# Kernel optimization log

Measured on AMD Instinct MI355X. Metric: run time of the kernel, lower is better.

## Reference

```python
"""One inference step (2 trunk layers) of a hybrid chunk-causal streaming encoder.

Each layer: x += W_out [DiffAttn | mLSTM | ChunkMLP](RMSNorm(x) W_in);  x += PEER(RMSNorm(x)).
A final RMSNorm follows the stack. Two request groups share all weights:
  (i)  x_prompt (BATCH, SEQ, D_MODEL): first SEQ frames of new streams, no history.
  (ii) x_sample (DEC_BATCH, DEC_SEQ, D_MODEL): next frames of running streams with caches.

Cache / state inputs (leading DEPTH axis, then DEC_BATCH):
  cache_k          (DEPTH, DEC_BATCH, PAST_LEN, DA_HEADS, 2*DA_HEAD_DIM)  differential-attn keys [k1|k2]
  cache_v          (DEPTH, DEC_BATCH, PAST_LEN, DA_HEADS, DA_VDIM)
  state_mlstm_c    (DEPTH, DEC_BATCH, ML_HEADS, ML_HEAD_DIM, ML_HEAD_DIM)  C[key_dim, value_dim]
  state_mlstm_n    (DEPTH, DEC_BATCH, ML_HEADS, ML_HEAD_DIM)
  state_mlstm_m    (DEPTH, DEC_BATCH, ML_HEADS)                          running-max stabiliser
  state_mlstm_conv (DEPTH, DEC_BATCH, ML_CONV-1, ML_WIDTH)               last conv input rows

Returned tuple:
  y_prompt        (BATCH, SEQ, D_MODEL)
  y_sample        (DEC_BATCH, DEC_SEQ, D_MODEL)
  new_k_prompt    (DEPTH, BATCH, SEQ, DA_HEADS, 2*DA_HEAD_DIM)
  new_v_prompt    (DEPTH, BATCH, SEQ, DA_HEADS, DA_VDIM)
  new_c_prompt    (DEPTH, BATCH, ML_HEADS, ML_HEAD_DIM, ML_HEAD_DIM)
  new_n_prompt    (DEPTH, BATCH, ML_HEADS, ML_HEAD_DIM)
  new_m_prompt    (DEPTH, BATCH, ML_HEADS)
  new_conv_prompt (DEPTH, BATCH, ML_CONV-1, ML_WIDTH)
  new_k_sample    (DEPTH, DEC_BATCH, DEC_SEQ, DA_HEADS, 2*DA_HEAD_DIM)
  new_v_sample    (DEPTH, DEC_BATCH, DEC_SEQ, DA_HEADS, DA_VDIM)
  new_c_sample    (DEPTH, DEC_BATCH, ML_HEADS, ML_HEAD_DIM, ML_HEAD_DIM)
  new_n_sample    (DEPTH, DEC_BATCH, ML_HEADS, ML_HEAD_DIM)
  new_m_sample    (DEPTH, DEC_BATCH, ML_HEADS)
  new_conv_sample (DEPTH, DEC_BATCH, ML_CONV-1, ML_WIDTH)
  new_cmv_sample  (DEPTH, DEC_BATCH, DEC_SEQ, CM_WIDTH)   chunk-MLP v rows opening a new 128-chunk
"""
import math
import jax, jax.numpy as jnp
from jax import lax
import numpy as np

D_MODEL = 1024
BATCH = 4
SEQ = 4096
DEPTH = 2
DEC_BATCH = 8
DEC_SEQ = 64
PAST_LEN = 1024

CHUNK = 64
DA_HEADS = 4
DA_HEAD_DIM = 64
DA_VDIM = 2 * DA_HEAD_DIM
DA_WIDTH = DA_HEADS * DA_VDIM
ML_HEADS = 4
ML_HEAD_DIM = 64
ML_WIDTH = ML_HEADS * ML_HEAD_DIM
ML_CONV = 4
CM_GROUPS = 4
CM_WIDTH = 256
CM_GROUP_DIM = CM_WIDTH // CM_GROUPS
CM_CHUNK = 128
MIX_WIDTH = DA_WIDTH + ML_WIDTH + CM_WIDTH
SPLIT_SIZES = (DA_WIDTH, DA_WIDTH, DA_WIDTH, ML_WIDTH, ML_WIDTH, ML_WIDTH, ML_HEADS, ML_HEADS, CM_WIDTH, CM_WIDTH)
IN_WIDTH = sum(SPLIT_SIZES)
PEER_HEADS = 8
PEER_KEYS = 128
PEER_EXPERTS = PEER_KEYS * PEER_KEYS
PEER_QDIM = 256
PEER_HALF = PEER_QDIM // 2
PEER_TOPK = 16
PEER_BLOCK = 128
REL_BUCKETS = 32
REL_MAX_DIST = 128
QBLOCK = 128
EPS = 1e-6
NEG_INF = -1e30


def rmsnorm(x, g):
    xf = x.astype(jnp.float32)
    y = xf * lax.rsqrt(jnp.mean(xf * xf, axis=-1, keepdims=True) + EPS)
    return (y * g.astype(jnp.float32)).astype(x.dtype)


def split_proj(p):
    offs = [int(o) for o in np.cumsum(SPLIT_SIZES)[:-1]]
    return jnp.split(p, offs, axis=-1)


def rel_bucket(rel):
    half = REL_BUCKETS // 2
    max_exact = half // 2
    ret = jnp.where(rel > 0, half, 0)
    n = jnp.abs(rel)
    nf = jnp.maximum(n, 1).astype(jnp.float32)
    large = max_exact + (jnp.log(nf / max_exact) / math.log(REL_MAX_DIST / max_exact)
                         * (half - max_exact)).astype(jnp.int32)
    large = jnp.minimum(large, half - 1)
    return ret + jnp.where(n < max_exact, n, large)


def rel_bias(q_pos, k_pos, table):
    b = rel_bucket(k_pos[None, :] - q_pos[:, None])
    return jnp.transpose(table[b], (2, 0, 1)).astype(jnp.float32)


def diff_weights(q, k, bias, mask, lam):
    s = jnp.einsum('bqhcd,bkhcd->bhcqk', q, k).astype(jnp.float32) * (DA_HEAD_DIM ** -0.5)
    s = s + bias[None, :, None]
    if mask is not None:
        s = jnp.where(mask, s, NEG_INF)
    p = jax.nn.softmax(s, axis=-1)
    return p[:, :, 0] - lam * p[:, :, 1]


def diff_attention_prompt(q, k, v, rel_table, lam):
    B, S = q.shape[0], q.shape[1]
    nb = S // QBLOCK
    kk = k.reshape(B, S, DA_HEADS, 2, DA_HEAD_DIM)
    k_pos = jnp.arange(S)
    qb = jnp.moveaxis(q.reshape(B, nb, QBLOCK, DA_HEADS, 2, DA_HEAD_DIM), 1, 0)

    def block(args):
        qi, bi = args
        q_pos = bi * QBLOCK + jnp.arange(QBLOCK)
        mask = (k_pos[None, :] // CHUNK) <= (q_pos[:, None] // CHUNK)
        a = diff_weights(qi, kk, rel_bias(q_pos, k_pos, rel_table), mask, lam)
        return jnp.einsum('bhqk,bkhv->bqhv', a.astype(v.dtype), v)

    o = lax.map(block, (qb, jnp.arange(nb)))
    return jnp.moveaxis(o, 0, 1).reshape(B, S, DA_HEADS, DA_VDIM)


def diff_attention_step(q, k_all, v_all, rel_table, lam, past_len):
    B, L = q.shape[0], q.shape[1]
    K = k_all.shape[1]
    kk = k_all.reshape(B, K, DA_HEADS, 2, DA_HEAD_DIM)
    q_pos = past_len + jnp.arange(L)
    k_pos = jnp.arange(K)
    a = diff_weights(q, kk, rel_bias(q_pos, k_pos, rel_table), None, lam)
    return jnp.einsum('bhqk,bkhv->bqhv', a.astype(v_all.dtype), v_all)


def causal_conv(x, prev, w, b):
    L = x.shape[1]
    xp = jnp.concatenate([prev, x], axis=1)
    y = b
    for i in range(ML_CONV):
        y = y + xp[:, i:i + L] * w[i]
    return y, xp[:, xp.shape[1] - (ML_CONV - 1):]


def mlstm_chunk(state, inp):
    C, n, m = state
    q, k, v, ig, lf = inp
    L = q.shape[2]
    F = jnp.cumsum(lf, axis=-1)
    causal = jnp.tril(jnp.ones((L, L), dtype=bool))
    D = jnp.where(causal, F[..., :, None] - F[..., None, :] + ig[..., None, :], NEG_INF)
    inter = F + m[..., None]
    m_t = jnp.maximum(inter, jnp.max(D, axis=-1))
    Sw = jnp.einsum('bhtd,bhsd->bhts', q, k) * jnp.exp(D - m_t[..., None])
    iw = jnp.exp(inter - m_t)
    num = jnp.einsum('bhts,bhsv->bhtv', Sw, v) + iw[..., None] * jnp.einsum('bhtd,bhdv->bhtv', q, C)
    den = jnp.sum(Sw, axis=-1) + iw * jnp.einsum('bhtd,bhd->bht', q, n)
    h = num / jnp.maximum(jnp.abs(den), jnp.exp(-m_t))[..., None]
    FL = F[..., -1]
    tail = FL[..., None] - F + ig
    m_new = jnp.maximum(FL + m, jnp.max(tail, axis=-1))
    wc = jnp.exp(FL + m - m_new)
    ws = jnp.exp(tail - m_new[..., None])
    C_new = wc[..., None, None] * C + jnp.einsum('bhs,bhsd,bhsv->bhdv', ws, k, v)
    n_new = wc[..., None] * n + jnp.einsum('bhs,bhsd->bhd', ws, k)
    return (C_new, n_new, m_new), h


def peer(x2d, w_q, sub_keys, u_tab, v_tab):
    T = x2d.shape[0]
    Tp = ((T + PEER_BLOCK - 1) // PEER_BLOCK) * PEER_BLOCK
    xb = jnp.pad(x2d, ((0, Tp - T), (0, 0))).reshape(Tp // PEER_BLOCK, PEER_BLOCK, D_MODEL)
    keys = sub_keys.astype(jnp.float32)

    def block(xi):
        q = (xi @ w_q).astype(jnp.float32).reshape(PEER_BLOCK, PEER_HEADS, PEER_QDIM)
        q = q * lax.rsqrt(jnp.mean(q * q, axis=-1, keepdims=True) + EPS)
        q = q.reshape(PEER_BLOCK, PEER_HEADS, 2, PEER_HALF)
        s = jnp.einsum('thcd,hckd->thck', q, keys)
        v1, i1 = lax.top_k(s[:, :, 0], PEER_TOPK)
        v2, i2 = lax.top_k(s[:, :, 1], PEER_TOPK)
        cand = (v1[..., :, None] + v2[..., None, :]).reshape(PEER_BLOCK, PEER_HEADS, PEER_TOPK * PEER_TOPK)
        vs, ci = lax.top_k(cand, PEER_TOPK)
        e = (jnp.take_along_axis(i1, ci // PEER_TOPK, axis=-1) * PEER_KEYS
             + jnp.take_along_axis(i2, ci % PEER_TOPK, axis=-1))
        g = jax.nn.softmax(vs, axis=-1)
        act = jax.nn.gelu(jnp.einsum('thkd,td->thk', u_tab[e], xi).astype(jnp.float32), approximate=False)
        return jnp.einsum('thk,thkd->td', (g * act).astype(v_tab.dtype), v_tab[e])

    y = lax.map(block, xb).reshape(Tp, D_MODEL)
    return y[:T]


def layer(x, past, l, rel_table, norm1_g, w_in, da_lambda, da_subln_g, ml_conv_w, ml_conv_b,
          ml_wq, ml_wk, ml_gate_b, ml_norm_g, ml_skip, cm_norm_g, cm_ws, cm_b, w_out,
          norm2_g, peer_wq, peer_keys, peer_u, peer_v):
    B, L = x.shape[0], x.shape[1]
    f32 = jnp.float32
    lam_init = 0.8 - 0.6 * math.exp(-0.3 * l)
    xn = rmsnorm(x, norm1_g)
    qa, ka, va, mc, mv, mo, mi, mf, cu, cv = split_proj(xn @ w_in)

    q = qa.reshape(B, L, DA_HEADS, 2, DA_HEAD_DIM)
    k_rows = ka.reshape(B, L, DA_HEADS, 2 * DA_HEAD_DIM)
    v_rows = va.reshape(B, L, DA_HEADS, DA_VDIM)
    lp = da_lambda.astype(f32)
    lam = jnp.exp(jnp.sum(lp[0] * lp[1])) - jnp.exp(jnp.sum(lp[2] * lp[3])) + lam_init
    if past is None:
        o_da = diff_attention_prompt(q, k_rows, v_rows, rel_table, lam)
    else:
        past_k, past_v = past[0], past[1]
        k_all = jnp.concatenate([past_k, k_rows], axis=1)
        v_all = jnp.concatenate([past_v, v_rows], axis=1)
        o_da = diff_attention_step(q, k_all, v_all, rel_table, lam, past_k.shape[1])
    o_da = (rmsnorm(o_da, da_subln_g) * (1.0 - lam_init)).reshape(B, L, DA_WIDTH)

    prev = jnp.zeros((B, ML_CONV - 1, ML_WIDTH), x.dtype) if past is None else past[5]
    cc, conv_new = causal_conv(mc, prev, ml_conv_w, ml_conv_b)
    cc = jax.nn.silu(cc)
    cch = cc.reshape(B, L, ML_HEADS, ML_HEAD_DIM)
    qm = jnp.einsum('blhd,hde->bhle', cch, ml_wq).astype(f32)
    km = jnp.einsum('blhd,hde->bhle', cch, ml_wk).astype(f32) * (ML_HEAD_DIM ** -0.5)
    vm = jnp.transpose(mv.reshape(B, L, ML_HEADS, ML_HEAD_DIM), (0, 2, 1, 3)).astype(f32)
    ig = jnp.transpose((mi + ml_gate_b[0]).astype(f32), (0, 2, 1))
    lf = jax.nn.log_sigmoid(jnp.transpose((mf + ml_gate_b[1]).astype(f32), (0, 2, 1)))
    if past is None:
        nc = L // CHUNK
        state0 = (jnp.zeros((B, ML_HEADS, ML_HEAD_DIM, ML_HEAD_DIM), f32),
                  jnp.zeros((B, ML_HEADS, ML_HEAD_DIM), f32),
                  jnp.zeros((B, ML_HEADS), f32))

        def to_chunks(t):
            return jnp.moveaxis(t.reshape(t.shape[:2] + (nc, CHUNK) + t.shape[3:]), 2, 0)

        (C_new, n_new, m_new), hs = lax.scan(
            mlstm_chunk, state0,
            (to_chunks(qm), to_chunks(km), to_chunks(vm), to_chunks(ig), to_chunks(lf)))
        h = jnp.moveaxis(hs, 0, 2).reshape(B, ML_HEADS, L, ML_HEAD_DIM)
    else:
        (C_new, n_new, m_new), h = mlstm_chunk(
            (past[2].astype(f32), past[3].astype(f32), past[4].astype(f32)), (qm, km, vm, ig, lf))
    h = jnp.transpose(h, (0, 2, 1, 3))
    hn = rmsnorm(h, ml_norm_g.reshape(ML_HEADS, ML_HEAD_DIM)).reshape(B, L, ML_WIDTH).astype(x.dtype)
    o_ml = (hn + ml_skip * cc) * jax.nn.sigmoid(mo)

    u = jax.nn.gelu(cu, approximate=False)
    vcm = rmsnorm(jax.nn.gelu(cv, approximate=False), cm_norm_g)
    ws = cm_ws * jnp.tril(jnp.ones((CM_CHUNK, CM_CHUNK), cm_ws.dtype))
    vg = vcm.reshape(B, L, CM_GROUPS, CM_GROUP_DIM)
    if past is None:
        nchunk = L // CM_CHUNK
        vgc = vg.reshape(B, nchunk, CM_CHUNK, CM_GROUPS, CM_GROUP_DIM)
        mixed = jnp.einsum('gts,bnsgd->bntgd', ws, vgc) + cm_b.T[None, None, :, :, None]
        mixed = mixed.reshape(B, L, CM_WIDTH)
    else:
        mixed = jnp.einsum('gts,bsgd->btgd', ws[:, :L, :L], vg) + cm_b[:, :L].T[None, :, :, None]
        mixed = mixed.reshape(B, L, CM_WIDTH)
    o_cm = u * mixed

    x = x + jnp.concatenate([o_da, o_ml, o_cm], axis=-1) @ w_out
    xn2 = rmsnorm(x, norm2_g).reshape(B * L, D_MODEL)
    x = x + peer(xn2, peer_wq, peer_keys, peer_u, peer_v).reshape(B, L, D_MODEL)
    if past is None:
        return x, (k_rows, v_rows, C_new, n_new, m_new, conv_new)
    return x, (k_rows, v_rows, C_new, n_new, m_new, conv_new, vcm)


def setup_inputs(seed: int = 0) -> dict:
    key = jax.random.key(seed)
    ks = jax.random.split(key, 32)
    nrm = jax.random.normal
    f32 = jnp.float32
    fb = jnp.linspace(3.0, 6.0, ML_HEADS, dtype=f32)
    gate_b = jnp.stack([0.1 * nrm(ks[12], (DEPTH, ML_HEADS), f32),
                        fb[None, :] + 0.1 * nrm(ks[13], (DEPTH, ML_HEADS), f32)], axis=1)
    return {
        "x_prompt": nrm(ks[0], (BATCH, SEQ, D_MODEL), f32),
        "x_sample": nrm(ks[1], (DEC_BATCH, DEC_SEQ, D_MODEL), f32),
        "cache_k": nrm(ks[2], (DEPTH, DEC_BATCH, PAST_LEN, DA_HEADS, 2 * DA_HEAD_DIM), f32),
        "cache_v": nrm(ks[3], (DEPTH, DEC_BATCH, PAST_LEN, DA_HEADS, DA_VDIM), f32),
        "state_mlstm_c": 0.3 * nrm(ks[4], (DEPTH, DEC_BATCH, ML_HEADS, ML_HEAD_DIM, ML_HEAD_DIM), f32),
        "state_mlstm_n": 0.3 * nrm(ks[5], (DEPTH, DEC_BATCH, ML_HEADS, ML_HEAD_DIM), f32),
        "state_mlstm_m": 0.5 * nrm(ks[6], (DEPTH, DEC_BATCH, ML_HEADS), f32),
        "state_mlstm_conv": nrm(ks[7], (DEPTH, DEC_BATCH, ML_CONV - 1, ML_WIDTH), f32),
        "norm1_g": 1.0 + 0.1 * nrm(ks[8], (DEPTH, D_MODEL), f32),
        "w_in": nrm(ks[9], (DEPTH, D_MODEL, IN_WIDTH), f32) * D_MODEL ** -0.5,
        "da_lambda": 0.1 * nrm(ks[10], (DEPTH, 4, DA_HEAD_DIM), f32),
        "da_subln_g": 1.0 + 0.1 * nrm(ks[11], (DEPTH, DA_VDIM), f32),
        "rel_bias_table": 0.5 * nrm(ks[14], (REL_BUCKETS, DA_HEADS), f32),
        "ml_conv_w": nrm(ks[15], (DEPTH, ML_CONV, ML_WIDTH), f32) * ML_CONV ** -0.5,
        "ml_conv_b": 0.05 * nrm(ks[16], (DEPTH, ML_WIDTH), f32),
        "ml_wq": nrm(ks[17], (DEPTH, ML_HEADS, ML_HEAD_DIM, ML_HEAD_DIM), f32) * ML_HEAD_DIM ** -0.5,
        "ml_wk": nrm(ks[18], (DEPTH, ML_HEADS, ML_HEAD_DIM, ML_HEAD_DIM), f32) * ML_HEAD_DIM ** -0.5,
        "ml_gate_b": gate_b,
        "ml_norm_g": 1.0 + 0.1 * nrm(ks[19], (DEPTH, ML_WIDTH), f32),
        "ml_skip": 1.0 + 0.1 * nrm(ks[20], (DEPTH, ML_WIDTH), f32),
        "cm_norm_g": 1.0 + 0.1 * nrm(ks[21], (DEPTH, CM_WIDTH), f32),
        "cm_ws": nrm(ks[22], (DEPTH, CM_GROUPS, CM_CHUNK, CM_CHUNK), f32) * CM_CHUNK ** -0.5,
        "cm_b": 1.0 + 0.1 * nrm(ks[23], (DEPTH, CM_GROUPS, CM_CHUNK), f32),
        "w_out": nrm(ks[24], (DEPTH, MIX_WIDTH, D_MODEL), f32) * MIX_WIDTH ** -0.5,
        "norm2_g": 1.0 + 0.1 * nrm(ks[25], (DEPTH, D_MODEL), f32),
        "peer_wq": nrm(ks[26], (DEPTH, D_MODEL, PEER_HEADS * PEER_QDIM), f32) * D_MODEL ** -0.5,
        "peer_keys": nrm(ks[27], (DEPTH, PEER_HEADS, 2, PEER_KEYS, PEER_HALF), f32) * PEER_HALF ** -0.5,
        "peer_u": nrm(ks[28], (DEPTH, PEER_EXPERTS, D_MODEL), f32) * D_MODEL ** -0.5,
        "peer_v": 0.1 * nrm(ks[29], (DEPTH, PEER_EXPERTS, D_MODEL), f32),
        "final_g": 1.0 + 0.1 * nrm(ks[30], (D_MODEL,), f32),
    }


def reference(x_prompt, x_sample, cache_k, cache_v, state_mlstm_c, state_mlstm_n, state_mlstm_m,
              state_mlstm_conv, norm1_g, w_in, da_lambda, da_subln_g, rel_bias_table, ml_conv_w,
              ml_conv_b, ml_wq, ml_wk, ml_gate_b, ml_norm_g, ml_skip, cm_norm_g, cm_ws, cm_b,
              w_out, norm2_g, peer_wq, peer_keys, peer_u, peer_v, final_g):
    hp, hs = x_prompt, x_sample
    st_p, st_s = [], []
    for l in range(DEPTH):
        lw = (norm1_g[l], w_in[l], da_lambda[l], da_subln_g[l], ml_conv_w[l], ml_conv_b[l],
              ml_wq[l], ml_wk[l], ml_gate_b[l], ml_norm_g[l], ml_skip[l], cm_norm_g[l], cm_ws[l],
              cm_b[l], w_out[l], norm2_g[l], peer_wq[l], peer_keys[l], peer_u[l], peer_v[l])
        hp, sp = layer(hp, None, l, rel_bias_table, *lw)
        past = (cache_k[l], cache_v[l], state_mlstm_c[l], state_mlstm_n[l], state_mlstm_m[l],
                state_mlstm_conv[l])
        hs, ss = layer(hs, past, l, rel_bias_table, *lw)
        st_p.append(sp)
        st_s.append(ss)
    y_prompt = rmsnorm(hp, final_g)
    y_sample = rmsnorm(hs, final_g)
    new_k_prompt = jnp.stack([s[0] for s in st_p])
    new_v_prompt = jnp.stack([s[1] for s in st_p])
    new_c_prompt = jnp.stack([s[2] for s in st_p])
    new_n_prompt = jnp.stack([s[3] for s in st_p])
    new_m_prompt = jnp.stack([s[4] for s in st_p])
    new_conv_prompt = jnp.stack([s[5] for s in st_p])
    new_k_sample = jnp.stack([s[0] for s in st_s])
    new_v_sample = jnp.stack([s[1] for s in st_s])
    new_c_sample = jnp.stack([s[2] for s in st_s])
    new_n_sample = jnp.stack([s[3] for s in st_s])
    new_m_sample = jnp.stack([s[4] for s in st_s])
    new_conv_sample = jnp.stack([s[5] for s in st_s])
    new_cmv_sample = jnp.stack([s[6] for s in st_s])
    return (y_prompt, y_sample, new_k_prompt, new_v_prompt, new_c_prompt, new_n_prompt, new_m_prompt,
            new_conv_prompt, new_k_sample, new_v_sample, new_c_sample, new_n_sample, new_m_sample,
            new_conv_sample, new_cmv_sample)
```

## Files before the change

### kernel.hip

```cpp
#include <hip/hip_runtime.h>
#include <hip/hip_cooperative_groups.h>
#include <cstdio>
#include <cstdint>

namespace cg = cooperative_groups;

typedef unsigned short bf16_t;
typedef __attribute__((ext_vector_type(8))) __bf16 bf16x8;
typedef __attribute__((ext_vector_type(2))) __bf16 bf16x2;
typedef __attribute__((ext_vector_type(16))) float f32x16;
typedef __attribute__((ext_vector_type(2))) float f32x2;

#define D_MODEL 1024
#define NTOK 16896
#define NPROMPT 16384
#define SEQ 4096
#define NIN 2816
#define EPS 1e-6f
#define LOG2E 1.4426950408889634f
#define SKEYS 1088
#define NCU_UNITS 1056

constexpr size_t O_Y_P = 0;
constexpr size_t O_Y_S = O_Y_P + 16777216;
constexpr size_t O_K_P = O_Y_S + 524288;
constexpr size_t O_V_P = O_K_P + 16777216;
constexpr size_t O_C_P = O_V_P + 16777216;
constexpr size_t O_N_P = O_C_P + 131072;
constexpr size_t O_M_P = O_N_P + 2048;
constexpr size_t O_CONV_P = O_M_P + 32;
constexpr size_t O_K_S = O_CONV_P + 6144;
constexpr size_t O_V_S = O_K_S + 524288;
constexpr size_t O_C_S = O_V_S + 524288;
constexpr size_t O_N_S = O_C_S + 262144;
constexpr size_t O_M_S = O_N_S + 4096;
constexpr size_t O_CONV_S = O_M_S + 64;
constexpr size_t O_CMV_S = O_CONV_S + 12288;

constexpr size_t al256(size_t v) { return (v + 255) / 256 * 256; }
constexpr int SP_st_c = 0;
constexpr int SP_st_n = 262144;
constexpr int SP_st_m = 266240;
constexpr int SP_st_conv = 266304;
constexpr int SP_norm1_g = 278592;
constexpr int SP_da_subln_g = 280640;
constexpr int SP_ml_conv_w = 280896;
constexpr int SP_ml_conv_b = 282944;
constexpr int SP_ml_wq = 283456;
constexpr int SP_ml_wk = 316224;
constexpr int SP_ml_gate_b = 348992;
constexpr int SP_ml_norm_g = 349056;
constexpr int SP_ml_skip = 349568;
constexpr int SP_cm_norm_g = 350080;
constexpr int SP_cm_ws = 350592;
constexpr int SP_cm_b = 481664;
constexpr int SP_norm2_g = 482688;
constexpr int SP_final_g = 484736;
constexpr int SP_TOTAL = 485760;
constexpr size_t WS_bar = 0;
constexpr size_t WS_lam = al256(WS_bar + 16384);
constexpr size_t WS_lut = al256(WS_lam + (256));
constexpr size_t WS_sp = al256(WS_lut + (4*256*4));
constexpr size_t WS_wt_in = al256(WS_sp + (SP_TOTAL*4));
constexpr size_t WS_wg = al256(WS_wt_in + ((size_t)2*NIN*1024*2));
constexpr size_t WS_wt_out = al256(WS_wg + ((size_t)2*8*1024*4));
constexpr size_t WS_wt_pq = al256(WS_wt_out + ((size_t)2*1024*1024*2));
constexpr size_t WS_keysb = al256(WS_wt_pq + ((size_t)2*2048*1024*2));
constexpr size_t WS_ub8 = al256(WS_keysb + ((size_t)2*16*128*128*2));
constexpr size_t WS_vb8 = al256(WS_ub8 + ((size_t)2*16384*1024));
constexpr size_t WS_us = al256(WS_vb8 + ((size_t)2*16384*1024));
constexpr size_t WS_vs = al256(WS_us + ((size_t)2*16384*4));
constexpr size_t WS_Kbs = al256(WS_vs + ((size_t)2*16384*4));
constexpr size_t WS_Vts = al256(WS_Kbs + ((size_t)2*8*SKEYS*512*2));
constexpr size_t WS_x = al256(WS_Vts + ((size_t)2*8*4*128*SKEYS*2));
constexpr size_t WS_xn = al256(WS_x + ((size_t)NTOK*1024*4));
constexpr size_t WS_R0 = al256(WS_xn + ((size_t)NTOK*1024*2));
constexpr size_t WS_R0x = WS_R0;
constexpr size_t WS_Qb = al256(WS_R0x + (0));
constexpr size_t WS_Kb = al256(WS_Qb + ((size_t)NTOK*512*2));
constexpr size_t WS_Vt = al256(WS_Kb + ((size_t)NPROMPT*512*2));
constexpr size_t WS_P5 = al256(WS_Vt + ((size_t)16*128*SEQ*2));
constexpr size_t WS_ig = al256(WS_P5 + ((size_t)NTOK*1280*4));
constexpr size_t WS_lf = al256(WS_ig + ((size_t)NTOK*4*4));
constexpr size_t WS_Fc = al256(WS_lf + ((size_t)NTOK*4*4));
constexpr size_t WS_cc = al256(WS_Fc + ((size_t)NTOK*4*4));
constexpr size_t WS_qm = al256(WS_cc + ((size_t)NTOK*256*4));
constexpr size_t WS_km = al256(WS_qm + ((size_t)NTOK*256*4));
constexpr size_t WS_mst = al256(WS_km + ((size_t)NTOK*256*4));
constexpr size_t WS_mnx = al256(WS_mst + (NCU_UNITS*4));
constexpr size_t WS_wcs = al256(WS_mnx + (NCU_UNITS*4));
constexpr size_t WS_FLs = al256(WS_wcs + (NCU_UNITS*4));
constexpr size_t WS_mxt = al256(WS_FLs + (NCU_UNITS*4));
constexpr size_t WS_U = al256(WS_mxt + (NCU_UNITS*4));
constexpr size_t WS_un = al256(WS_U + ((size_t)NCU_UNITS*4096*4));
constexpr size_t WS_Cst = al256(WS_un + ((size_t)NCU_UNITS*64*4));
constexpr size_t WS_nst = al256(WS_Cst + ((size_t)NCU_UNITS*4096*4));
constexpr size_t WS_END_MIXER = al256(WS_nst + ((size_t)NCU_UNITS*64*4));
constexpr size_t WS_qp = al256(WS_R0x + (0));
constexpr size_t WS_sc = al256(WS_qp + ((size_t)NTOK*2048*2));
constexpr size_t WS_eidx = al256(WS_sc + ((size_t)NTOK*2048*4));
constexpr size_t WS_egate = al256(WS_eidx + ((size_t)NTOK*128*4));
constexpr size_t WS_esu = al256(WS_egate + ((size_t)NTOK*128*4));
constexpr size_t WS_ssp = al256(WS_esu + ((size_t)NTOK*128*4));
constexpr size_t WS_END_PEER = al256(WS_ssp + ((size_t)NTOK*32*4));
constexpr size_t WS_NEED = WS_END_MIXER > WS_END_PEER ? WS_END_MIXER : WS_END_PEER;

struct Params {
  const float* in[30];
  float* out;
  char* ws;
  __device__ __forceinline__ const float* x_prompt() const { return in[0]; }
  __device__ __forceinline__ const float* x_sample() const { return in[1]; }
  __device__ __forceinline__ const float* cache_k() const { return in[2]; }
  __device__ __forceinline__ const float* cache_v() const { return in[3]; }
  __device__ __forceinline__ const float* w_in() const { return in[9]; }
  __device__ __forceinline__ const float* da_lambda() const { return in[10]; }
  __device__ __forceinline__ const float* rel_table() const { return in[12]; }
  __device__ __forceinline__ const float* w_out() const { return in[23]; }
  __device__ __forceinline__ const float* peer_wq() const { return in[25]; }
  __device__ __forceinline__ const float* peer_keys() const { return in[26]; }
  __device__ __forceinline__ const float* peer_u() const { return in[27]; }
  __device__ __forceinline__ const float* peer_v() const { return in[28]; }
  __device__ __forceinline__ const float* st_c() const { return reinterpret_cast<const float*>(ws + WS_sp) + SP_st_c; }
  __device__ __forceinline__ const float* st_n() const { return reinterpret_cast<const float*>(ws + WS_sp) + SP_st_n; }
  __device__ __forceinline__ const float* st_m() const { return reinterpret_cast<const float*>(ws + WS_sp) + SP_st_m; }
  __device__ __forceinline__ const float* st_conv() const { return reinterpret_cast<const float*>(ws + WS_sp) + SP_st_conv; }
  __device__ __forceinline__ const float* norm1_g() const { return reinterpret_cast<const float*>(ws + WS_sp) + SP_norm1_g; }
  __device__ __forceinline__ const float* da_subln_g() const { return reinterpret_cast<const float*>(ws + WS_sp) + SP_da_subln_g; }
  __device__ __forceinline__ const float* ml_conv_w() const { return reinterpret_cast<const float*>(ws + WS_sp) + SP_ml_conv_w; }
  __device__ __forceinline__ const float* ml_conv_b() const { return reinterpret_cast<const float*>(ws + WS_sp) + SP_ml_conv_b; }
  __device__ __forceinline__ const float* ml_wq() const { return reinterpret_cast<const float*>(ws + WS_sp) + SP_ml_wq; }
  __device__ __forceinline__ const float* ml_wk() const { return reinterpret_cast<const float*>(ws + WS_sp) + SP_ml_wk; }
  __device__ __forceinline__ const float* ml_gate_b() const { return reinterpret_cast<const float*>(ws + WS_sp) + SP_ml_gate_b; }
  __device__ __forceinline__ const float* ml_norm_g() const { return reinterpret_cast<const float*>(ws + WS_sp) + SP_ml_norm_g; }
  __device__ __forceinline__ const float* ml_skip() const { return reinterpret_cast<const float*>(ws + WS_sp) + SP_ml_skip; }
  __device__ __forceinline__ const float* cm_norm_g() const { return reinterpret_cast<const float*>(ws + WS_sp) + SP_cm_norm_g; }
  __device__ __forceinline__ const float* cm_ws() const { return reinterpret_cast<const float*>(ws + WS_sp) + SP_cm_ws; }
  __device__ __forceinline__ const float* cm_b() const { return reinterpret_cast<const float*>(ws + WS_sp) + SP_cm_b; }
  __device__ __forceinline__ const float* norm2_g() const { return reinterpret_cast<const float*>(ws + WS_sp) + SP_norm2_g; }
  __device__ __forceinline__ const float* final_g() const { return reinterpret_cast<const float*>(ws + WS_sp) + SP_final_g; }
  __device__ __forceinline__ float* lam() const { return reinterpret_cast<float*>(ws + WS_lam); }
  __device__ __forceinline__ float* lut() const { return reinterpret_cast<float*>(ws + WS_lut); }
  __device__ __forceinline__ float* sp() const { return reinterpret_cast<float*>(ws + WS_sp); }
  __device__ __forceinline__ bf16_t* wt_in() const { return reinterpret_cast<bf16_t*>(ws + WS_wt_in); }
  __device__ __forceinline__ float* wg() const { return reinterpret_cast<float*>(ws + WS_wg); }
  __device__ __forceinline__ bf16_t* wt_out() const { return reinterpret_cast<bf16_t*>(ws + WS_wt_out); }
  __device__ __forceinline__ bf16_t* wt_pq() const { return reinterpret_cast<bf16_t*>(ws + WS_wt_pq); }
  __device__ __forceinline__ bf16_t* keysb() const { return reinterpret_cast<bf16_t*>(ws + WS_keysb); }
  __device__ __forceinline__ unsigned char* ub8() const { return reinterpret_cast<unsigned char*>(ws + WS_ub8); }
  __device__ __forceinline__ unsigned char* vb8() const { return reinterpret_cast<unsigned char*>(ws + WS_vb8); }
  __device__ __forceinline__ float* us() const { return reinterpret_cast<float*>(ws + WS_us); }
  __device__ __forceinline__ float* vs() const { return reinterpret_cast<float*>(ws + WS_vs); }
  __device__ __forceinline__ bf16_t* Kbs() const { return reinterpret_cast<bf16_t*>(ws + WS_Kbs); }
  __device__ __forceinline__ bf16_t* Vts() const { return reinterpret_cast<bf16_t*>(ws + WS_Vts); }
  __device__ __forceinline__ float* x() const { return reinterpret_cast<float*>(ws + WS_x); }
  __device__ __forceinline__ bf16_t* xn() const { return reinterpret_cast<bf16_t*>(ws + WS_xn); }
  __device__ __forceinline__ bf16_t* Qb() const { return reinterpret_cast<bf16_t*>(ws + WS_Qb); }
  __device__ __forceinline__ bf16_t* Kb() const { return reinterpret_cast<bf16_t*>(ws + WS_Kb); }
  __device__ __forceinline__ bf16_t* Vt() const { return reinterpret_cast<bf16_t*>(ws + WS_Vt); }
  __device__ __forceinline__ float* P5() const { return reinterpret_cast<float*>(ws + WS_P5); }
  __device__ __forceinline__ float* ig() const { return reinterpret_cast<float*>(ws + WS_ig); }
  __device__ __forceinline__ float* lf() const { return reinterpret_cast<float*>(ws + WS_lf); }
  __device__ __forceinline__ float* Fc() const { return reinterpret_cast<float*>(ws + WS_Fc); }
  __device__ __forceinline__ float* cc() const { return reinterpret_cast<float*>(ws + WS_cc); }
  __device__ __forceinline__ float* qm() const { return reinterpret_cast<float*>(ws + WS_qm); }
  __device__ __forceinline__ float* km() const { return reinterpret_cast<float*>(ws + WS_km); }
  __device__ __forceinline__ float* mst() const { return reinterpret_cast<float*>(ws + WS_mst); }
  __device__ __forceinline__ float* mnx() const { return reinterpret_cast<float*>(ws + WS_mnx); }
  __device__ __forceinline__ float* wcs() const { return reinterpret_cast<float*>(ws + WS_wcs); }
  __device__ __forceinline__ float* FLs() const { return reinterpret_cast<float*>(ws + WS_FLs); }
  __device__ __forceinline__ float* mxt() const { return reinterpret_cast<float*>(ws + WS_mxt); }
  __device__ __forceinline__ float* U() const { return reinterpret_cast<float*>(ws + WS_U); }
  __device__ __forceinline__ float* un() const { return reinterpret_cast<float*>(ws + WS_un); }
  __device__ __forceinline__ float* Cst() const { return reinterpret_cast<float*>(ws + WS_Cst); }
  __device__ __forceinline__ float* nst() const { return reinterpret_cast<float*>(ws + WS_nst); }
  __device__ __forceinline__ bf16_t* qp() const { return reinterpret_cast<bf16_t*>(ws + WS_qp); }
  __device__ __forceinline__ float* sc() const { return reinterpret_cast<float*>(ws + WS_sc); }
  __device__ __forceinline__ int* eidx() const { return reinterpret_cast<int*>(ws + WS_eidx); }
  __device__ __forceinline__ float* egate() const { return reinterpret_cast<float*>(ws + WS_egate); }
  __device__ __forceinline__ float* esu() const { return reinterpret_cast<float*>(ws + WS_esu); }
  __device__ __forceinline__ float* ssp() const { return reinterpret_cast<float*>(ws + WS_ssp); }
  __device__ __forceinline__ int* tl() const { return reinterpret_cast<int*>(ws + WS_sc); }
};

__device__ __forceinline__ unsigned pack2(float a, float b) {
  f32x2 v = {a, b};
  bf16x2 r = __builtin_convertvector(v, bf16x2);
  return *reinterpret_cast<unsigned*>(&r);
}
__device__ __forceinline__ bf16_t f2bf(float a) { return (bf16_t)(pack2(a, 0.f) & 0xFFFFu); }
__device__ __forceinline__ float bf_lo(unsigned u) { return __uint_as_float(u << 16); }
__device__ __forceinline__ float bf_hi(unsigned u) { return __uint_as_float(u & 0xFFFF0000u); }
__device__ __forceinline__ float gelu_exact(float x) { return 0.5f * x * (1.f + erff(x * 0.70710678118654752f)); }
__device__ __forceinline__ float sigmoidf_(float x) { return 1.f / (1.f + __expf(-x)); }
template <int CTRL>
__device__ __forceinline__ float dpp_f(float v) {
  return __builtin_bit_cast(float, __builtin_amdgcn_update_dpp(0, __builtin_bit_cast(int, v), CTRL, 0xf, 0xf, true));
}
__device__ __forceinline__ float swap16_sum(float x) {
  auto s = __builtin_amdgcn_permlane16_swap(__float_as_uint(x), __float_as_uint(x), false, false);
  return __uint_as_float(s[0]) + __uint_as_float(s[1]);
}
__device__ __forceinline__ float swap32_sum(float x) {
  auto s = __builtin_amdgcn_permlane32_swap(__float_as_uint(x), __float_as_uint(x), false, false);
  return __uint_as_float(s[0]) + __uint_as_float(s[1]);
}
__device__ __forceinline__ float swap16_max(float x) {
  auto s = __builtin_amdgcn_permlane16_swap(__float_as_uint(x), __float_as_uint(x), false, false);
  return fmaxf(__uint_as_float(s[0]), __uint_as_float(s[1]));
}
__device__ __forceinline__ float swap32_max(float x) {
  auto s = __builtin_amdgcn_permlane32_swap(__float_as_uint(x), __float_as_uint(x), false, false);
  return fmaxf(__uint_as_float(s[0]), __uint_as_float(s[1]));
}
__device__ __forceinline__ float row16_sum(float v) {
  v += dpp_f<0xB1>(v); v += dpp_f<0x4E>(v); v += dpp_f<0x141>(v); v += dpp_f<0x140>(v);
  return v;
}
__device__ __forceinline__ float row16_max(float v) {
  v = fmaxf(v, dpp_f<0xB1>(v)); v = fmaxf(v, dpp_f<0x4E>(v)); v = fmaxf(v, dpp_f<0x141>(v)); v = fmaxf(v, dpp_f<0x140>(v));
  return v;
}
__device__ __forceinline__ float wave_sum(float v) { return swap32_sum(swap16_sum(row16_sum(v))); }
__device__ __forceinline__ float wave_max(float v) { return swap32_max(swap16_max(row16_max(v))); }
__device__ __forceinline__ const float* xrow_in(const Params& p, int l, int t) {
  if (l == 0) return (t < NPROMPT) ? p.x_prompt() + (size_t)t * D_MODEL : p.x_sample() + (size_t)(t - NPROMPT) * D_MODEL;
  return p.x() + (size_t)t * D_MODEL;
}
__device__ __forceinline__ bf16x8 as_bf16x8(uint4 v) { return *reinterpret_cast<bf16x8*>(&v); }

__device__ __forceinline__ int tid_opaque() { int t = threadIdx.x; asm volatile("" : "+v"(t)); return t; }
__device__ __forceinline__ int sgpr_opaque(int v) { asm volatile("" : "+s"(v)); return v; }
__device__ __forceinline__ int bid_opaque(int v) { asm volatile("" : "+s"(v)); __builtin_assume(v >= 0); __builtin_assume(v < 1024); return v; }
__device__ __forceinline__ int nblk_opaque(int v) { asm volatile("" : "+s"(v)); __builtin_assume(v >= 1); __builtin_assume(v <= 1024); return v; }
#define LAS __attribute__((address_space(3)))
#ifndef PROBE
#define PROBE 0
#endif
#define SMEM_BYTES 73728

__device__ __forceinline__ void transpose_tile(const float* __restrict__ src, int lds, bf16_t* __restrict__ dst, int K, int n0, int k0,
                               int gate_skip, float* tile  ) {
  const int tid = tid_opaque();
  const int c = tid & 63, r0 = tid >> 6;
  int n = n0 + c;
  int col = n + ((gate_skip && n >= 2304) ? 8 : 0);
#pragma unroll 4
  for (int j = 0; j < 16; ++j) {
    int r = r0 + 4 * j;
    tile[r * 65 + c] = src[(size_t)(k0 + r) * lds + col];
  }
  __syncthreads();
  const int nn = tid >> 2, kg = (tid & 3) * 16;
  unsigned w[8];
#pragma unroll
  for (int j = 0; j < 8; ++j) w[j] = pack2(tile[(kg + 2 * j) * 65 + nn], tile[(kg + 2 * j + 1) * 65 + nn]);
  uint4* d = reinterpret_cast<uint4*>(dst + (size_t)(n0 + nn) * K + k0 + kg);
  d[0] = make_uint4(w[0], w[1], w[2], w[3]);
  d[1] = make_uint4(w[4], w[5], w[6], w[7]);
  __syncthreads();
}

__device__ __forceinline__ int rel_bucket_dev(int rel) {
  int ret = rel > 0 ? 16 : 0;
  int n = rel < 0 ? -rel : rel;
  int b;
  if (n < 8) b = n;
  else if (n < 12) b = 8;
  else if (n < 16) b = 9;
  else if (n < 23) b = 10;
  else if (n < 32) b = 11;
  else if (n < 46) b = 12;
  else if (n < 64) b = 13;
  else if (n < 91) b = 14;
  else b = 15;
  return ret + b;
}

__device__ __forceinline__ void ph_prep(const Params& p, char* smem, int bid, int nblk) {
  const int tid = tid_opaque();
  float* tile = reinterpret_cast<float*>(smem);
  for (int u = bid; u < 2 * 1472; u += nblk) {
    int l = u / 1472, r = u % 1472;
    if (r < 704) {
      int nt = r / 16, kt = r % 16;
      transpose_tile(p.w_in() + (size_t)l * 1024 * 2824, 2824, p.wt_in() + (size_t)l * NIN * 1024, 1024, nt * 64, kt * 64, 1, tile);
    } else if (r < 960) {
      r -= 704; int nt = r / 16, kt = r % 16;
      transpose_tile(p.w_out() + (size_t)l * 1024 * 1024, 1024, p.wt_out() + (size_t)l * 1024 * 1024, 1024, nt * 64, kt * 64, 0, tile);
    } else {
      r -= 960; int nt = r / 16, kt = r % 16;
      transpose_tile(p.peer_wq() + (size_t)l * 1024 * 2048, 2048, p.wt_pq() + (size_t)l * 2048 * 1024, 1024, nt * 64, kt * 64, 0, tile);
    }
  }
  for (int u = bid; u < 1024; u += nblk) {
    int kt = u & 15, h = (u >> 4) & 3, b = (u >> 6) & 7, l = u >> 9;
    const float* src = p.cache_v() + (((size_t)(l * 8 + b) * 1024 + kt * 64) * 4 + h) * 128;
    {
      int c = tid & 127, r0 = tid >> 7;
      for (int j = 0; j < 32; ++j) { int r = r0 + 2 * j; tile[r * 129 + c] = src[(size_t)r * 512 + c]; }
    }
    __syncthreads();
    {
      int dv = tid >> 1, half = tid & 1;
      bf16_t* dst = p.Vts() + ((size_t)((l * 8 + b) * 4 + h) * 128 + dv) * SKEYS + kt * 64 + half * 32;
      unsigned w[16];
#pragma unroll
      for (int j = 0; j < 16; ++j) {
        int pos0 = half * 32 + 2 * j;
        int blk = (pos0 >> 2) & 3;
        int oblk = (blk == 1) ? 2 : (blk == 2 ? 1 : blk);
        int key0 = (pos0 & ~15) + oblk * 4 + (pos0 & 3);
        w[j] = pack2(tile[key0 * 129 + dv], tile[(key0 + 1) * 129 + dv]);
      }
      uint4* d4 = reinterpret_cast<uint4*>(dst);
      d4[0] = make_uint4(w[0], w[1], w[2], w[3]);
      d4[1] = make_uint4(w[4], w[5], w[6], w[7]);
      d4[2] = make_uint4(w[8], w[9], w[10], w[11]);
      d4[3] = make_uint4(w[12], w[13], w[14], w[15]);
    }
    __syncthreads();
  }
  const size_t gtid = (size_t)bid * 256 + tid, gsz = (size_t)nblk * 256;
  {
    const int lane = tid & 63, wv = tid >> 6;
    for (int r = bid * 4 + wv; r < 2 * 32768; r += nblk * 4) {
      const int tab = r >> 15, row = r & 32767;
      const float* src = (tab == 0 ? p.peer_u() : p.peer_v()) + (size_t)row * 1024 + lane * 16;
      float4 f0 = reinterpret_cast<const float4*>(src)[0], f1 = reinterpret_cast<const float4*>(src)[1];
      float4 f2 = reinterpret_cast<const float4*>(src)[2], f3 = reinterpret_cast<const float4*>(src)[3];
      float am = fmaxf(fmaxf(fmaxf(fabsf(f0.x), fabsf(f0.y)), fmaxf(fabsf(f0.z), fabsf(f0.w))),
                       fmaxf(fmaxf(fabsf(f1.x), fabsf(f1.y)), fmaxf(fabsf(f1.z), fabsf(f1.w))));
      am = fmaxf(am, fmaxf(fmaxf(fmaxf(fabsf(f2.x), fabsf(f2.y)), fmaxf(fabsf(f2.z), fabsf(f2.w))),
                           fmaxf(fmaxf(fabsf(f3.x), fabsf(f3.y)), fmaxf(fabsf(f3.z), fabsf(f3.w)))));
      am = wave_max(am);
      const float sc = am > 0.f ? 224.f / am : 1.f;
      int w0 = 0, w1 = 0, w2 = 0, w3 = 0;
      w0 = __builtin_amdgcn_cvt_pk_fp8_f32(f0.x * sc, f0.y * sc, w0, false); w0 = __builtin_amdgcn_cvt_pk_fp8_f32(f0.z * sc, f0.w * sc, w0, true);
      w1 = __builtin_amdgcn_cvt_pk_fp8_f32(f1.x * sc, f1.y * sc, w1, false); w1 = __builtin_amdgcn_cvt_pk_fp8_f32(f1.z * sc, f1.w * sc, w1, true);
      w2 = __builtin_amdgcn_cvt_pk_fp8_f32(f2.x * sc, f2.y * sc, w2, false); w2 = __builtin_amdgcn_cvt_pk_fp8_f32(f2.z * sc, f2.w * sc, w2, true);
      w3 = __builtin_amdgcn_cvt_pk_fp8_f32(f3.x * sc, f3.y * sc, w3, false); w3 = __builtin_amdgcn_cvt_pk_fp8_f32(f3.z * sc, f3.w * sc, w3, true);
      unsigned char* dst = (tab == 0 ? p.ub8() : p.vb8()) + (size_t)row * 1024 + lane * 16;
      *reinterpret_cast<uint4*>(dst) = make_uint4((unsigned)w0, (unsigned)w1, (unsigned)w2, (unsigned)w3);
      if (lane == 0) (tab == 0 ? p.us() : p.vs())[row] = am > 0.f ? am * (1.f / 224.f) : 1.f;
    }
  }
  {
    const size_t n8 = (size_t)2 * 16 * 128 * 128 / 8;
    for (size_t i = gtid; i < n8; i += gsz) {
      float4 a = reinterpret_cast<const float4*>(p.peer_keys())[2 * i], b = reinterpret_cast<const float4*>(p.peer_keys())[2 * i + 1];
      reinterpret_cast<uint4*>(p.keysb())[i] = make_uint4(pack2(a.x, a.y), pack2(a.z, a.w), pack2(b.x, b.y), pack2(b.z, b.w));
    }
  }
  {
    const size_t n8 = (size_t)2 * 8 * 1024 * 512 / 8;
    for (size_t i = gtid; i < n8; i += gsz) {
      size_t e = i * 8;
      size_t lb = e / (1024 * 512), rem = e % (1024 * 512);
      float4 a = reinterpret_cast<const float4*>(p.cache_k())[2 * i], b = reinterpret_cast<const float4*>(p.cache_k())[2 * i + 1];
      *reinterpret_cast<uint4*>(p.Kbs() + lb * (SKEYS * 512) + rem) = make_uint4(pack2(a.x, a.y), pack2(a.z, a.w), pack2(b.x, b.y), pack2(b.z, b.w));
    }
  }
  for (size_t i = gtid; i < 2 * 8 * 1024; i += gsz) {
    int l = (int)(i / 8192), r = (int)(i % 8192), g = r / 1024, k = r % 1024;
    p.wg()[i] = p.w_in()[((size_t)l * 1024 + k) * 2824 + 2304 + g];
  }
  {
    float* sp = reinterpret_cast<float*>(p.ws + WS_sp);
    for (size_t i = gtid; i < 262144; i += gsz) sp[SP_st_c + i] = p.in[4][i];
    for (size_t i = gtid; i < 4096; i += gsz) sp[SP_st_n + i] = p.in[5][i];
    for (size_t i = gtid; i < 64; i += gsz) sp[SP_st_m + i] = p.in[6][i];
    for (size_t i = gtid; i < 12288; i += gsz) sp[SP_st_conv + i] = p.in[7][i];
    for (size_t i = gtid; i < 2048; i += gsz) sp[SP_norm1_g + i] = p.in[8][i];
    for (size_t i = gtid; i < 256; i += gsz) sp[SP_da_subln_g + i] = p.in[11][i];
    for (size_t i = gtid; i < 2048; i += gsz) sp[SP_ml_conv_w + i] = p.in[13][i];
    for (size_t i = gtid; i < 512; i += gsz) sp[SP_ml_conv_b + i] = p.in[14][i];
    for (size_t i = gtid; i < 32768; i += gsz) sp[SP_ml_wq + i] = p.in[15][i];
    for (size_t i = gtid; i < 32768; i += gsz) sp[SP_ml_wk + i] = p.in[16][i];
    for (size_t i = gtid; i < 16; i += gsz) sp[SP_ml_gate_b + i] = p.in[17][i];
    for (size_t i = gtid; i < 512; i += gsz) sp[SP_ml_norm_g + i] = p.in[18][i];
    for (size_t i = gtid; i < 512; i += gsz) sp[SP_ml_skip + i] = p.in[19][i];
    for (size_t i = gtid; i < 512; i += gsz) sp[SP_cm_norm_g + i] = p.in[20][i];
    for (size_t i = gtid; i < 131072; i += gsz) sp[SP_cm_ws + i] = p.in[21][i];
    for (size_t i = gtid; i < 1024; i += gsz) sp[SP_cm_b + i] = p.in[22][i];
    for (size_t i = gtid; i < 2048; i += gsz) sp[SP_norm2_g + i] = p.in[24][i];
    for (size_t i = gtid; i < 1024; i += gsz) sp[SP_final_g + i] = p.in[29][i];
  }
  if (bid == 0) {
    for (int i = tid; i < 4 * 256; i += 256) {
      int h = i >> 8, j = i & 255;
      int rel = j - 191; if (rel > 63) rel = 63;
      p.lut()[i] = p.rel_table()[rel_bucket_dev(rel) * 4 + h] * LOG2E;
    }
    if (tid < 2) {
      const float* lp = p.da_lambda() + tid * 256;
      float s01 = 0.f, s23 = 0.f;
      for (int d = 0; d < 64; ++d) { s01 += lp[d] * lp[64 + d]; s23 += lp[128 + d] * lp[192 + d]; }
      float lam_init = 0.8f - 0.6f * expf(-0.3f * (float)tid);
      p.lam()[tid] = expf(s01) - expf(s23) + lam_init;
    }
  }
}

template <int MODE>
__device__ __forceinline__ void ph_rmsnorm(const Params& p, int l, int bid, int nblk) {
  const int lane = tid_opaque() & 63, w = tid_opaque() >> 6;
  const float* g = (MODE == 0) ? p.norm1_g() + l * 1024 : (MODE == 1 ? p.norm2_g() + l * 1024 : p.final_g());
  float4 gv[4];
#pragma unroll
  for (int j = 0; j < 4; ++j) gv[j] = reinterpret_cast<const float4*>(g)[lane + 64 * j];
  for (int t = bid * 4 + w; t < NTOK; t += nblk * 4) {
    const float* xr = (MODE == 0) ? xrow_in(p, l, t) : p.x() + (size_t)t * 1024;
    float4 xv[4];
    float ss = 0.f;
#pragma unroll
    for (int j = 0; j < 4; ++j) {
      xv[j] = reinterpret_cast<const float4*>(xr)[lane + 64 * j];
      ss += xv[j].x * xv[j].x + xv[j].y * xv[j].y + xv[j].z * xv[j].z + xv[j].w * xv[j].w;
    }
    ss = wave_sum(ss);
    float r = rsqrtf(ss * (1.f / 1024.f) + EPS);
#pragma unroll
    for (int j = 0; j < 4; ++j) {
      xv[j].x *= r * gv[j].x; xv[j].y *= r * gv[j].y; xv[j].z *= r * gv[j].z; xv[j].w *= r * gv[j].w;
    }
    if (MODE == 2) {
      float* o = (t < NPROMPT) ? p.out + O_Y_P + (size_t)t * 1024 : p.out + O_Y_S + (size_t)(t - NPROMPT) * 1024;
#pragma unroll
      for (int j = 0; j < 4; ++j) reinterpret_cast<float4*>(o)[lane + 64 * j] = xv[j];
    } else {
      uint2* o = reinterpret_cast<uint2*>(p.xn() + (size_t)t * 1024);
#pragma unroll
      for (int j = 0; j < 4; ++j) o[lane + 64 * j] = make_uint2(pack2(xv[j].x, xv[j].y), pack2(xv[j].z, xv[j].w));
    }
    if (MODE == 0) {
      float pre[8];
#pragma unroll
      for (int i = 0; i < 8; ++i) {
        const float4* wr = reinterpret_cast<const float4*>(p.wg() + ((size_t)l * 8 + i) * 1024);
        float s = 0.f;
#pragma unroll
        for (int j = 0; j < 4; ++j) {
          float4 wv = wr[lane + 64 * j];
          s += xv[j].x * wv.x + xv[j].y * wv.y + xv[j].z * wv.z + xv[j].w * wv.w;
        }
        pre[i] = wave_sum(s);
      }
      if (lane < 4) {
        float a = pre[0]; a = lane == 1 ? pre[1] : a; a = lane == 2 ? pre[2] : a; a = lane == 3 ? pre[3] : a;
        float f = pre[4]; f = lane == 1 ? pre[5] : f; f = lane == 2 ? pre[6] : f; f = lane == 3 ? pre[7] : f;
        p.ig()[(size_t)t * 4 + lane] = a + p.ml_gate_b()[l * 8 + lane];
        float z = f + p.ml_gate_b()[l * 8 + 4 + lane];
        p.lf()[(size_t)t * 4 + lane] = fminf(z, 0.f) - log1pf(expf(-fabsf(z)));
      }
    }
  }
}

__device__ __forceinline__ int mono_key(float v) { int b = __float_as_int(v); return b ^ ((b >> 31) & 0x7FFFFFFF); }
__device__ __forceinline__ float mono_val(int k) { int b = k ^ ((k >> 31) & 0x7FFFFFFF); return __int_as_float(b); }

__device__ __forceinline__ int med3i(int a, int b, int c) { return max(min(a, b), min(max(a, b), c)); }
#define INS16(L, kv)                                                          \
  {                                                                           \
    const int _v = (kv);                                                      \
    _Pragma("unroll") for (int _j = 15; _j >= 1; --_j) L[_j] = med3i(L[_j - 1], L[_j], _v); \
    L[0] = max(L[0], _v);                                                     \
  }


enum { EPI_WIN = 0, EPI_WOUT = 1, EPI_PQ = 2, EPI_SC = 3 };

template <int EPI>
__device__ __forceinline__ void gemm_store(const Params& p, int l, int t, int n, float v) {
  if (EPI == EPI_WOUT) {
    const float* xi = xrow_in(p, l, t);
    p.x()[(size_t)t * 1024 + n] = xi[n] + v;
  } else if (EPI == EPI_PQ) {
    p.qp()[(size_t)t * 2048 + n] = f2bf(v);
  } else if (EPI == EPI_SC) {
    p.sc()[(size_t)t * 2048 + n] = v;
  }
}

template <int EPI>
__device__ __forceinline__ void ph_gemm(const Params& p, int l, char* smem, int bid, int nblk) {
  constexpr int NT = (EPI == EPI_WIN) ? 22 : (EPI == EPI_WOUT ? 8 : 16);
  constexpr int MT = NTOK / 128;
  constexpr int K = (EPI == EPI_SC) ? 128 : 1024;
  constexpr int NK = K / 64;
  const bf16_t* A; int lda; const bf16_t* Bt; int ldb;
  if (EPI == EPI_WIN) { A = p.xn(); lda = 1024; Bt = p.wt_in() + (size_t)l * NIN * 1024; ldb = 1024; }
  else if (EPI == EPI_WOUT) { A = p.xn(); lda = 1024; Bt = p.wt_out() + (size_t)l * 1024 * 1024; ldb = 1024; }
  else if (EPI == EPI_PQ) { A = p.xn(); lda = 1024; Bt = p.wt_pq() + (size_t)l * 2048 * 1024; ldb = 1024; }
  else { A = p.qp(); lda = 2048; Bt = p.keysb() + (size_t)l * 16 * 128 * 128; ldb = 128; }

  const int tid = tid_opaque(), lane = tid & 63, w = tid >> 6;
  const int wm = w >> 1, wn = w & 1, lr = lane & 31, lh = lane >> 5;
  char* sA = smem;
  char* sB = smem + 32768;
  const int ld_c = tid & 7, ld_r = tid >> 3;

  const int nx = nblk >> 3;
  constexpr int FG = MT / 8, LR = MT % 8;
  for (int rnd = 0;; ++rnd) {
    const int q = (nblk & 7) ? rnd * nblk + bid : rnd * nblk + (bid & 7) * nx + (bid >> 3);
    if (q >= MT * NT) break;
    int mt, nt;
    if (q < FG * 8 * NT) { const int mg = q / (8 * NT), rem = q % (8 * NT); nt = rem >> 3; mt = mg * 8 + (rem & 7); }
    else { const int q2 = q - FG * 8 * NT; nt = q2 / (LR > 0 ? LR : 1); mt = FG * 8 + q2 % (LR > 0 ? LR : 1); }
    const bf16_t* Ag = A + (size_t)(mt * 128) * lda + ((EPI == EPI_SC) ? nt * 128 : 0);
    const bf16_t* Bg = Bt + (size_t)(nt * 128) * ldb;
    f32x16 acc[2][2];
#pragma unroll
    for (int i = 0; i < 2; ++i)
#pragma unroll
      for (int j = 0; j < 2; ++j)
#pragma unroll
        for (int r = 0; r < 16; ++r) acc[i][j][r] = 0.f;

    const int g_row = w * 32 + (lane >> 3);
    const int g_pc = lane & 7;
    const bf16_t* Ath = Ag + (size_t)g_row * lda;
    const bf16_t* Bth = Bg + (size_t)g_row * ldb;
#define GEMM_STAGE(KT, BUF)                                                                                          \
  _Pragma("unroll") for (int j = 0; j < 4; ++j) {                                                                    \
    const int row = g_row + 8 * j;                                                                                   \
    const int cch = g_pc ^ ((row >> 1) & 7);                                                                         \
    __builtin_amdgcn_global_load_lds((const unsigned*)(Ath + (size_t)(8 * j) * lda + (KT) * 64 + cch * 8),           \
                                     (LAS unsigned*)(sA + (BUF) * 16384 + (w * 4 + j) * 1024 + lane * 16), 16, 0, 0); \
    __builtin_amdgcn_global_load_lds((const unsigned*)(Bth + (size_t)(8 * j) * ldb + (KT) * 64 + cch * 8),           \
                                     (LAS unsigned*)(sB + (BUF) * 16384 + (w * 4 + j) * 1024 + lane * 16), 16, 0, 0); \
  }
    GEMM_STAGE(0, 0)
    __syncthreads();
    for (int kt = 0; kt < NK; ++kt) {
      const int buf = kt & 1;
      if (kt + 1 < NK) { GEMM_STAGE(kt + 1, buf ^ 1) }
      const char* cA = sA + buf * 16384;
      const char* cB = sB + buf * 16384;
#pragma unroll
      for (int ks = 0; ks < 4; ++ks) {
        bf16x8 af[2], bfr[2];
#pragma unroll
        for (int i = 0; i < 2; ++i) {
          int row = wm * 64 + i * 32 + lr; int pc = (ks * 2 + lh) ^ ((row >> 1) & 7);
          af[i] = as_bf16x8(*reinterpret_cast<const uint4*>(cA + row * 128 + pc * 16));
        }
#pragma unroll
        for (int j = 0; j < 2; ++j) {
          int row = wn * 64 + j * 32 + lr; int pc = (ks * 2 + lh) ^ ((row >> 1) & 7);
          bfr[j] = as_bf16x8(*reinterpret_cast<const uint4*>(cB + row * 128 + pc * 16));
        }
#pragma unroll
        for (int i = 0; i < 2; ++i)
#pragma unroll
          for (int j = 0; j < 2; ++j)
            acc[i][j] = __builtin_amdgcn_mfma_f32_32x32x16_bf16(af[i], bfr[j], acc[i][j], 0, 0, 0);
      }
      __syncthreads();
    }
    if (EPI == EPI_PQ) {
      int lane_q = lane; asm volatile("" : "+v"(lane_q));
      const int lr = lane_q & 31, lh = lane_q >> 5;
      char* sA2 = smem;
      char* sB2 = smem + 32768;
      const bf16_t* kg = p.keysb() + ((size_t)l * 16 + nt) * 128 * 128;
#pragma unroll
      for (int jj = 0; jj < 8; ++jj) {
        const int I = w * 8 + jj;
        const int row = I * 4 + (lane_q >> 4);
        const int cch = (lane_q & 15) ^ (row & 15);
        __builtin_amdgcn_global_load_lds((const unsigned*)(kg + (size_t)row * 128 + cch * 8),
                                         (LAS unsigned*)(sB2 + I * 1024 + lane_q * 16), 16, 0, 0);
      }
#pragma unroll
      for (int i = 0; i < 2; ++i) {
        float rs[16];
#pragma unroll
        for (int r = 0; r < 16; ++r) rs[r] = 0.f;
#pragma unroll
        for (int j = 0; j < 2; ++j) {
          const int n = wn * 64 + j * 32 + lr;
#pragma unroll
          for (int r = 0; r < 16; ++r) {
            const int row = wm * 64 + i * 32 + (r & 3) + 8 * (r >> 2) + 4 * lh;
            const float v = acc[i][j][r];
            rs[r] += v * v;
            *reinterpret_cast<bf16_t*>(sA2 + row * 256 + (((n >> 3) ^ (row & 15)) * 16) + (n & 7) * 2) = f2bf(v);
          }
        }
#pragma unroll
        for (int r = 0; r < 16; ++r) {
          const float s = swap16_sum(row16_sum(rs[r]));
          if (lr == 0) {
            const int t = mt * 128 + wm * 64 + i * 32 + (r & 3) + 8 * (r >> 2) + 4 * lh;
            p.ssp()[(size_t)t * 32 + nt * 2 + wn] = s;
          }
        }
      }
      __syncthreads();
      f32x16 sc2[2][2];
#pragma unroll
      for (int i = 0; i < 2; ++i)
#pragma unroll
        for (int j = 0; j < 2; ++j)
#pragma unroll
          for (int r = 0; r < 16; ++r) sc2[i][j][r] = 0.f;
#pragma unroll
      for (int ks = 0; ks < 8; ++ks) {
        bf16x8 af[2], bfr[2];
#pragma unroll
        for (int i = 0; i < 2; ++i) {
          const int row = wm * 64 + i * 32 + lr;
          af[i] = as_bf16x8(*reinterpret_cast<const uint4*>(sA2 + row * 256 + (((ks * 2 + lh) ^ (row & 15)) * 16)));
        }
#pragma unroll
        for (int j = 0; j < 2; ++j) {
          const int row = wn * 64 + j * 32 + lr;
          bfr[j] = as_bf16x8(*reinterpret_cast<const uint4*>(sB2 + row * 256 + (((ks * 2 + lh) ^ (row & 15)) * 16)));
        }
#pragma unroll
        for (int i = 0; i < 2; ++i)
#pragma unroll
          for (int j = 0; j < 2; ++j)
            sc2[i][j] = __builtin_amdgcn_mfma_f32_32x32x16_bf16(af[i], bfr[j], sc2[i][j], 0, 0, 0);
      }
      __syncthreads();
      float* sS = reinterpret_cast<float*>(smem);
#pragma unroll
      for (int i = 0; i < 2; ++i)
#pragma unroll
        for (int j = 0; j < 2; ++j)
#pragma unroll
          for (int r = 0; r < 16; ++r) {
            const int row = wm * 64 + i * 32 + (r & 3) + 8 * (r >> 2) + 4 * lh;
            sS[row * 129 + wn * 64 + j * 32 + lr] = sc2[i][j][r];
          }
      __syncthreads();
      {
        int tq = tid; asm volatile("" : "+v"(tq));
        const int tk = tq & 127, hl = tq >> 7;
        int L[16];
#pragma unroll
        for (int j = 0; j < 16; ++j) L[j] = (int)0x80000000;
        const float* srow = sS + tk * 129 + hl * 64;
#pragma unroll 4
        for (int s = 0; s < 64; ++s) {
          const int key = (mono_key(srow[s]) & ~127) | (127 - (hl * 64 + s));
          INS16(L, key)
        }
        int4* dst = reinterpret_cast<int4*>(p.tl() + (((size_t)(mt * 128 + tk) * 16 + nt) * 2 + hl) * 16);
        dst[0] = make_int4(L[0], L[1], L[2], L[3]); dst[1] = make_int4(L[4], L[5], L[6], L[7]);
        dst[2] = make_int4(L[8], L[9], L[10], L[11]); dst[3] = make_int4(L[12], L[13], L[14], L[15]);
      }
      __syncthreads();
    } else if (EPI != EPI_WIN) {
#pragma unroll
      for (int i = 0; i < 2; ++i)
#pragma unroll
        for (int j = 0; j < 2; ++j)
#pragma unroll
          for (int r = 0; r < 16; ++r) {
            int t = mt * 128 + wm * 64 + i * 32 + (r & 3) + 8 * (r >> 2) + 4 * lh;
            int n = nt * 128 + wn * 64 + j * 32 + lr;
            gemm_store<EPI>(p, l, t, n, acc[i][j][r]);
          }
    } else {
      const int seg = nt >> 2;
#pragma unroll
      for (int i = 0; i < 2; ++i)
#pragma unroll
        for (int j = 0; j < 2; ++j) {
          const int n = nt * 128 + wn * 64 + j * 32 + lr;
          if (nt < 4) {
#pragma unroll
            for (int r = 0; r < 16; ++r) {
              int t = mt * 128 + wm * 64 + i * 32 + (r & 3) + 8 * (r >> 2) + 4 * lh;
              p.Qb()[(size_t)t * 512 + n] = f2bf(acc[i][j][r] * (0.125f * LOG2E));
            }
          } else if (nt < 8) {
            const int n2 = n - 512;
#pragma unroll
            for (int r = 0; r < 16; ++r) {
              int t = mt * 128 + wm * 64 + i * 32 + (r & 3) + 8 * (r >> 2) + 4 * lh;
              float v = acc[i][j][r];
              if (t < NPROMPT) {
                p.out[O_K_P + (size_t)l * (4 * 4096 * 512) + (size_t)t * 512 + n2] = v;
                p.Kb()[(size_t)t * 512 + n2] = f2bf(v);
              } else {
                int ts = t - NPROMPT, b = ts >> 6, ii = ts & 63;
                p.out[O_K_S + (size_t)l * (8 * 64 * 512) + (size_t)ts * 512 + n2] = v;
                p.Kbs()[((size_t)(l * 8 + b) * SKEYS + 1024 + ii) * 512 + n2] = f2bf(v);
              }
            }
          } else if (nt < 12) {
            const int n2 = n - 1024, h = n2 >> 7, dv = n2 & 127;
#pragma unroll
            for (int rg = 0; rg < 4; ++rg) {
              int tb = mt * 128 + wm * 64 + i * 32 + 8 * rg + 4 * lh;
              float v0 = acc[i][j][rg * 4 + 0], v1 = acc[i][j][rg * 4 + 1], v2 = acc[i][j][rg * 4 + 2], v3 = acc[i][j][rg * 4 + 3];
              uint2 pk = make_uint2(pack2(v0, v1), pack2(v2, v3));
              int posblk = 2 * lh + (rg & 1);
              if (tb < NPROMPT) {
                float* o = p.out + O_V_P + (size_t)l * (4 * 4096 * 512) + (size_t)tb * 512 + n2;
                o[0] = v0; o[512] = v1; o[1024] = v2; o[1536] = v3;
                int b = tb >> 12, s = tb & 4095;
                int pos = (s & ~15) + posblk * 4;
                *reinterpret_cast<uint2*>(p.Vt() + ((size_t)(b * 4 + h) * 128 + dv) * SEQ + pos) = pk;
              } else {
                int ts = tb - NPROMPT, b = ts >> 6, ii = ts & 63;
                float* o = p.out + O_V_S + (size_t)l * (8 * 64 * 512) + (size_t)ts * 512 + n2;
                o[0] = v0; o[512] = v1; o[1024] = v2; o[1536] = v3;
                int pos = 1024 + (ii & ~15) + posblk * 4;
                *reinterpret_cast<uint2*>(p.Vts() + ((size_t)((l * 8 + b) * 4 + h) * 128 + dv) * SKEYS + pos) = pk;
              }
            }
          } else {
            const int n2 = n - 1536;
            const bool act = (n >= 2304);
#pragma unroll
            for (int r = 0; r < 16; ++r) {
              int t = mt * 128 + wm * 64 + i * 32 + (r & 3) + 8 * (r >> 2) + 4 * lh;
              float v = acc[i][j][r];
              if (act) v = gelu_exact(v);
              p.P5()[(size_t)t * 1280 + n2] = v;
            }
          }
        }
      (void)seg;
    }
  }
}

struct WorkQ { unsigned* cnt; volatile int* slot; };
__device__ __forceinline__ int wq_next(const WorkQ& q) {
  __syncthreads();
  if (threadIdx.x == 0) *q.slot = (int)__hip_atomic_fetch_add(q.cnt, 1u, __ATOMIC_RELAXED, __HIP_MEMORY_SCOPE_AGENT);
  __syncthreads();
  return __builtin_amdgcn_readfirstlane(*q.slot);
}

__device__ __forceinline__ int ph_attn(const Params& p, int l, char* smem, const WorkQ& wq) {
  const int tid = tid_opaque(), lane = tid & 63, w = tid >> 6;
  const int c = w >> 1, qhalf = w & 1, lr = lane & 31, lh = lane >> 5;
  float* sLut = reinterpret_cast<float*>(smem + 65536);
  float* sO2 = reinterpret_cast<float*>(smem);
  const float lam = p.lam()[l];
  const float lam_init = 0.8f - 0.6f * expf(-0.3f * (float)l);

  int uu;
  for (uu = wq_next(wq); uu < 1056; uu = wq_next(wq)) {
    int b, h, qc, S, qrow0; const bf16_t *Kbase, *Vbase;
    bool samp = false; int u2 = uu;
    if (uu >= 752 && uu < 784) samp = true; else if (uu >= 784) u2 = uu - 32;
    if (!samp) {
      qc = 63 - (u2 >> 4); int bh = u2 & 15; b = bh >> 2; h = bh & 3; S = SEQ;
      Kbase = p.Kb() + (size_t)b * SEQ * 512 + h * 128;
      Vbase = p.Vt() + (size_t)(b * 4 + h) * 128 * SEQ;
      qrow0 = b * SEQ + qc * 64;
    } else {
      int us = uu - 752; b = us >> 2; h = us & 3; qc = 16; S = SKEYS;
      Kbase = p.Kbs() + (size_t)(l * 8 + b) * SKEYS * 512 + h * 128;
      Vbase = p.Vts() + (size_t)((l * 8 + b) * 4 + h) * 128 * SKEYS;
      qrow0 = NPROMPT + b * 64;
    }
    const int ntiles = qc + 1;
    __syncthreads();
    sLut[tid] = p.lut()[h * 256 + tid];
    if (tid < 128) sLut[256 + tid] = p.da_subln_g()[l * 128 + tid];
    bf16x8 qf[4];
    {
      const bf16_t* qrow = p.Qb() + (size_t)(qrow0 + qhalf * 32 + lr) * 512 + h * 128 + c * 64 + lh * 8;
#pragma unroll
      for (int ks = 0; ks < 4; ++ks) qf[ks] = as_bf16x8(*reinterpret_cast<const uint4*>(qrow + ks * 16));
    }
    f32x16 o[4];
#pragma unroll
    for (int d = 0; d < 4; ++d)
#pragma unroll
      for (int r = 0; r < 16; ++r) o[d][r] = 0.f;
    float m_run = -1e30f, l_run = 0.f;
    const float c15 = p.lut()[h * 256];

    const char* Kt = reinterpret_cast<const char*>(Kbase);
    const char* Vb = reinterpret_cast<const char*>(Vbase);
    const int g_r8 = lane >> 3, g_pc = lane & 7;
#define ATTN_STAGE(KT, BUF)                                                                                         \
  _Pragma("unroll") for (int j = 0; j < 4; ++j) {                                                                   \
    const int I = w * 4 + j;                                                                                        \
    const int rk = (I & 7) * 8 + g_r8;                                                                              \
    const unsigned kof = (unsigned)rk * 1024u + (unsigned)(I >> 3) * 128u + (unsigned)((g_pc ^ ((rk >> 1) & 7)) * 16); \
    __builtin_amdgcn_global_load_lds((const unsigned*)(Kt + (size_t)(KT) * 65536 + kof),                            \
                                     (LAS unsigned*)(smem + (BUF) * 32768 + I * 1024 + lane * 16), 16, 0, 0);       \
    const int rv = I * 8 + g_r8;                                                                                    \
    const unsigned vof = (unsigned)rv * (unsigned)(S * 2) + (unsigned)((g_pc ^ ((rv >> 1) & 7)) * 16);              \
    __builtin_amdgcn_global_load_lds((const unsigned*)(Vb + (size_t)(KT) * 128 + vof),                              \
                                     (LAS unsigned*)(smem + (BUF) * 32768 + 16384 + I * 1024 + lane * 16), 16, 0, 0); \
  }
    ATTN_STAGE(0, 0)
    __syncthreads();
    for (int kt = 0; kt < ntiles; ++kt) {
      const int buf = kt & 1;
      if (kt + 1 < ntiles) { ATTN_STAGE(kt + 1, buf ^ 1) }
      const char* sK = smem + buf * 32768;
      const char* sV = sK + 16384;
      f32x16 s[2];
      {
        bf16x8 kf[2][4];
#pragma unroll
        for (int kb = 0; kb < 2; ++kb)
#pragma unroll
          for (int ks = 0; ks < 4; ++ks) {
            int row = kb * 32 + lr; int pc = (ks * 2 + lh) ^ ((row >> 1) & 7);
            kf[kb][ks] = as_bf16x8(*reinterpret_cast<const uint4*>(sK + c * 8192 + row * 128 + pc * 16));
          }
        __builtin_amdgcn_sched_barrier(0);
#pragma unroll
        for (int kb = 0; kb < 2; ++kb) {
#pragma unroll
          for (int r = 0; r < 16; ++r) s[kb][r] = 0.f;
#pragma unroll
          for (int ks = 0; ks < 4; ++ks) s[kb] = __builtin_amdgcn_mfma_f32_32x32x16_bf16(kf[kb][ks], qf[ks], s[kb], 0, 0, 0);
        }
      }
      bf16x8 vfa[2][4];
#pragma unroll
      for (int k2 = 0; k2 < 2; ++k2)
#pragma unroll
        for (int d = 0; d < 4; ++d) {
          int row = d * 32 + lr; int pc = (k2 * 2 + lh) ^ ((row >> 1) & 7);
          vfa[k2][d] = as_bf16x8(*reinterpret_cast<const uint4*>(sV + row * 128 + pc * 16));
        }
      __builtin_amdgcn_sched_barrier(0);
      float boff = c15;
      if (kt >= qc - 2) {
        const int base = (kt - qc) * 64 - (qhalf * 32 + lr) + 191 + 4 * lh;
#pragma unroll
        for (int kb = 0; kb < 2; ++kb)
#pragma unroll
          for (int r = 0; r < 16; ++r) s[kb][r] += sLut[base + kb * 32 + (r & 3) + 8 * (r >> 2)];
        boff = 0.f;
      }
      float mx = s[0][0];
#pragma unroll
      for (int kb = 0; kb < 2; ++kb)
#pragma unroll
        for (int r = 0; r < 16; ++r) mx = fmaxf(mx, s[kb][r]);
      mx = swap32_max(mx) + boff;
      if (__any(mx > m_run)) {
        const float m_new = fmaxf(m_run, mx);
        const float alpha = __builtin_amdgcn_exp2f(m_run - m_new);
        m_run = m_new;
        l_run *= alpha;
#pragma unroll
        for (int d = 0; d < 4; ++d)
#pragma unroll
          for (int r = 0; r < 16; ++r) o[d][r] *= alpha;
      }
      const float eoff = boff - m_run;
      float ps = 0.f;
#pragma unroll
      for (int kb = 0; kb < 2; ++kb)
#pragma unroll
        for (int r = 0; r < 16; ++r) { float pv = __builtin_amdgcn_exp2f(s[kb][r] + eoff); s[kb][r] = pv; ps += pv; }
      l_run += ps;
      bf16x8 pf[4];
#pragma unroll
      for (int ks2 = 0; ks2 < 4; ++ks2) {
        const int kb = ks2 >> 1, sh = (ks2 & 1) * 8;
        uint4 pw = make_uint4(pack2(s[kb][sh + 0], s[kb][sh + 1]), pack2(s[kb][sh + 2], s[kb][sh + 3]),
                              pack2(s[kb][sh + 4], s[kb][sh + 5]), pack2(s[kb][sh + 6], s[kb][sh + 7]));
        pf[ks2] = as_bf16x8(pw);
      }
      __builtin_amdgcn_sched_barrier(0);
#define ATTN_VREAD(DST, K2)                                                                        \
  _Pragma("unroll") for (int d = 0; d < 4; ++d) {                                                  \
    int row = d * 32 + lr; int pc = ((K2) * 2 + lh) ^ ((row >> 1) & 7);                            \
    DST[d] = as_bf16x8(*reinterpret_cast<const uint4*>(sV + row * 128 + pc * 16));                 \
  }
#define ATTN_PV(SRC, K2) \
  _Pragma("unroll") for (int d = 0; d < 4; ++d) o[d] = __builtin_amdgcn_mfma_f32_32x32x16_bf16(SRC[d], pf[K2], o[d], 0, 0, 0);
      bf16x8 vfc[4];
      ATTN_VREAD(vfc, 2)
      ATTN_PV(vfa[0], 0)
      __builtin_amdgcn_sched_barrier(0);
      ATTN_VREAD(vfa[0], 3)
      ATTN_PV(vfa[1], 1)
      __builtin_amdgcn_sched_barrier(0);
      ATTN_PV(vfc, 2)
      ATTN_PV(vfa[0], 3)
      __syncthreads();
    }
    int lane_e = lane; asm volatile("" : "+v"(lane_e));
    const int lr_e = lane_e & 31, lh_e = lane_e >> 5;
    float lt = swap32_sum(l_run);
    float inv = 1.f / lt;
    __syncthreads();
    if (c == 1) {
#pragma unroll
      for (int d = 0; d < 4; ++d)
#pragma unroll
        for (int r = 0; r < 16; ++r) sO2[(qhalf * 64 + d * 16 + r) * 64 + lane_e] = o[d][r] * inv;
    }
    __syncthreads();
    if (c == 0) {
      float ss = 0.f;
#pragma unroll
      for (int d = 0; d < 4; ++d)
#pragma unroll
        for (int r = 0; r < 16; ++r) {
          float v = o[d][r] * inv - lam * sO2[(qhalf * 64 + d * 16 + r) * 64 + lane_e];
          o[d][r] = v; ss += v * v;
        }
      ss = swap32_sum(ss);
      const float rn = rsqrtf(ss * (1.f / 128.f) + EPS) * (1.f - lam_init);
      const float* gs = sLut + 256;
      bf16_t* orow = p.xn() + (size_t)(qrow0 + qhalf * 32 + lr_e) * 1024 + h * 128;
#pragma unroll
      for (int d = 0; d < 4; ++d)
#pragma unroll
        for (int rg = 0; rg < 4; ++rg) {
          int dv = d * 32 + 8 * rg + 4 * lh_e;
          float4 g4 = *reinterpret_cast<const float4*>(gs + dv);
          uint2 pk = make_uint2(pack2(o[d][rg * 4 + 0] * rn * g4.x, o[d][rg * 4 + 1] * rn * g4.y),
                                pack2(o[d][rg * 4 + 2] * rn * g4.z, o[d][rg * 4 + 3] * rn * g4.w));
          *reinterpret_cast<uint2*>(orow + dv) = pk;
        }
    }
  }
  return uu;
}

template <int K>
__device__ __forceinline__ void mfma32_f32(f32x16& acc, const float* a, int a_rs, int a_ks, const float* b, int b_ks, int b_js, int lane) {
  const float* ap = a + (lane & 31) * a_rs + (lane >> 5) * a_ks;
  const float* bp = b + (lane >> 5) * b_ks + (lane & 31) * b_js;
#pragma unroll 8
  for (int k = 0; k < K; k += 2) acc = __builtin_amdgcn_mfma_f32_32x32x2f32(ap[k * a_ks], bp[k * b_ks], acc, 0, 0, 0);
}
__device__ __forceinline__ void zero16(f32x16& a) {
#pragma unroll
  for (int r = 0; r < 16; ++r) a[r] = 0.f;
}

__device__ __forceinline__ int ph_mlconv(const Params& p, int l, char* smem, const WorkQ& wq, int item) {
  const int tid = tid_opaque();
  float* s_mc = reinterpret_cast<float*>(smem);
  float* s_cc = s_mc + 67 * 64;
  float* s_wq = s_cc + 64 * 65;
  float* s_wk = s_wq + 4096;
  for (; item < 1056 + 264 * 4; item = wq_next(wq)) {
    const int u = item - 1056;
    const int ci = u >> 2, h = u & 3;
    int token0, bq; bool samp = ci >= 256;
    if (!samp) token0 = ci * 64; else token0 = NPROMPT + (ci - 256) * 64;
    bq = samp ? (ci - 256) : (ci >> 6);
    const int cidx = samp ? 0 : (ci & 63);
    __syncthreads();
    for (int i = tid; i < 67 * 64; i += 256) {
      int r = i >> 6, d = i & 63;
      float v;
      if (r >= 3) v = p.P5()[(size_t)(token0 + r - 3) * 1280 + h * 64 + d];
      else if (samp) v = p.st_conv()[((size_t)(l * 8 + bq) * 3 + r) * 256 + h * 64 + d];
      else if (cidx == 0) v = 0.f;
      else v = p.P5()[(size_t)(token0 + r - 3) * 1280 + h * 64 + d];
      s_mc[i] = v;
    }
    for (int i = tid; i < 4096; i += 256) {
      s_wq[i] = p.ml_wq()[(size_t)(l * 4 + h) * 4096 + i];
      s_wk[i] = p.ml_wk()[(size_t)(l * 4 + h) * 4096 + i];
    }
    __syncthreads();
    {
      const int d = tid & 63, t0 = tid >> 6;
      const int ch = h * 64 + d;
      const float w0 = p.ml_conv_w()[(l * 4 + 0) * 256 + ch], w1 = p.ml_conv_w()[(l * 4 + 1) * 256 + ch];
      const float w2 = p.ml_conv_w()[(l * 4 + 2) * 256 + ch], w3 = p.ml_conv_w()[(l * 4 + 3) * 256 + ch];
      const float bb = p.ml_conv_b()[l * 256 + ch];
      for (int t = t0; t < 64; t += 4) {
        float y = bb + w0 * s_mc[t * 64 + d] + w1 * s_mc[(t + 1) * 64 + d] + w2 * s_mc[(t + 2) * 64 + d] + w3 * s_mc[(t + 3) * 64 + d];
        y = y * sigmoidf_(y);
        s_cc[t * 65 + d] = y;
        p.cc()[(size_t)(token0 + t) * 256 + ch] = y;
      }
      if (samp || cidx == 63) {
        if (tid < 192) {
          int r = tid >> 6;
          float v = s_mc[(64 + r) * 64 + d];
          if (samp) p.out[O_CONV_S + ((size_t)(l * 8 + bq) * 3 + r) * 256 + ch] = v;
          else p.out[O_CONV_P + ((size_t)(l * 4 + bq) * 3 + r) * 256 + ch] = v;
        }
      }
    }
    __syncthreads();
    {
      const int lane = tid & 63, w = tid >> 6, ti = w >> 1, tj = w & 1;
      f32x16 aq, ak; zero16(aq); zero16(ak);
      mfma32_f32<64>(aq, s_cc + ti * 32 * 65, 65, 1, s_wq + tj * 32, 64, 1, lane);
      mfma32_f32<64>(ak, s_cc + ti * 32 * 65, 65, 1, s_wk + tj * 32, 64, 1, lane);
#pragma unroll
      for (int r = 0; r < 16; ++r) {
        const int t = ti * 32 + (r & 3) + 8 * (r >> 2) + 4 * (lane >> 5);
        const size_t o = (size_t)(token0 + t) * 256 + h * 64 + tj * 32 + (lane & 31);
        p.qm()[o] = aq[r];
        p.km()[o] = ak[r] * 0.125f;
      }
      if (w == 0) {
        const int t = token0 + lane;
        const float lfv = p.lf()[(size_t)t * 4 + h], igv = p.ig()[(size_t)t * 4 + h];
        float F = lfv;
#pragma unroll
        for (int d = 1; d < 64; d <<= 1) { float n = __shfl_up(F, d); if (lane >= d) F += n; }
        const float FL = __shfl(F, 63);
        const float mx = wave_max(FL - F + igv);
        p.Fc()[(size_t)t * 4 + h] = F;
        if (lane == 0) {
          const int cu = samp ? 1024 + bq * 4 + h : (bq * 4 + h) * 64 + cidx;
          p.FLs()[cu] = FL; p.mxt()[cu] = mx;
        }
      }
    }
  }
  return item;
}

__device__ __forceinline__ void cu_decode(int cu, int& token0, int& h) {
  if (cu < 1024) { int bh = cu >> 6, c = cu & 63; token0 = (bh >> 2) * SEQ + c * 64; h = bh & 3; }
  else { int us = cu - 1024; token0 = NPROMPT + (us >> 2) * 64; h = us & 3; }
}

__device__ __forceinline__ void ph_mlU(const Params& p, int l, char* smem, int bid, int nblk) {
  const int tid = tid_opaque();
  const int lane = tid & 63, w = tid >> 6, ti = w >> 1, tj = w & 1;
  float* s_k = reinterpret_cast<float*>(smem);
  float* s_v = s_k + 4096;
  for (int cu = bid; cu < NCU_UNITS; cu += nblk) {
    int token0, h; cu_decode(cu, token0, h);
    float m0, mn, FL;
    {
      const bool samp = cu >= 1024;
      const int cu0 = samp ? cu : (cu & ~63), c = samp ? 0 : (cu & 63);
      float flv = 0.f, mxv = 0.f;
      if (lane <= c) { flv = p.FLs()[cu0 + lane]; mxv = p.mxt()[cu0 + lane]; }
      float m = samp ? p.st_m()[l * 32 + (cu - 1024)] : 0.f;
      for (int j = 0; j < c; ++j) {
        const float fj = __int_as_float(__builtin_amdgcn_readlane(__float_as_int(flv), j));
        const float xj = __int_as_float(__builtin_amdgcn_readlane(__float_as_int(mxv), j));
        m = fmaxf(fj + m, xj);
      }
      FL = __int_as_float(__builtin_amdgcn_readlane(__float_as_int(flv), c));
      const float xc = __int_as_float(__builtin_amdgcn_readlane(__float_as_int(mxv), c));
      m0 = m; mn = fmaxf(FL + m, xc);
      if (tid == 0) {
        p.mst()[cu] = m0; p.mnx()[cu] = mn; p.wcs()[cu] = expf(FL + m0 - mn);
        if (samp) p.out[O_M_S + l * 32 + (cu - 1024)] = mn;
        else if (c == 63) p.out[O_M_P + l * 16 + (cu >> 6)] = mn;
      }
    }
    __syncthreads();
    for (int i = tid; i < 1024; i += 256) {
      int s = i >> 4, d4 = (i & 15) * 4;
      const int t = token0 + s;
      float wsv = expf(FL - p.Fc()[(size_t)t * 4 + h] + p.ig()[(size_t)t * 4 + h] - mn);
      float4 k4 = *reinterpret_cast<const float4*>(p.km() + (size_t)t * 256 + h * 64 + d4);
      float4 v4 = *reinterpret_cast<const float4*>(p.P5() + (size_t)t * 1280 + 256 + h * 64 + d4);
      *reinterpret_cast<float4*>(s_k + s * 64 + d4) = make_float4(k4.x * wsv, k4.y * wsv, k4.z * wsv, k4.w * wsv);
      *reinterpret_cast<float4*>(s_v + s * 64 + d4) = v4;
    }
    __syncthreads();
    f32x16 acc; zero16(acc);
    mfma32_f32<64>(acc, s_k + ti * 32, 1, 64, s_v + tj * 32, 64, 1, lane);
#pragma unroll
    for (int r = 0; r < 16; ++r) {
      const int d = ti * 32 + (r & 3) + 8 * (r >> 2) + 4 * (lane >> 5);
      p.U()[(size_t)cu * 4096 + d * 64 + tj * 32 + (lane & 31)] = acc[r];
    }
    if (tid < 64) {
      float s0 = 0.f;
      for (int s = 0; s < 64; ++s) s0 += s_k[s * 64 + tid];
      p.un()[(size_t)cu * 64 + tid] = s0;
    }
  }
}

__device__ __forceinline__ void ph_mlscan(const Params& p, int l, int bid, int nblk) {
  const size_t gtid = (size_t)bid * 256 + tid_opaque(), gsz = (size_t)nblk * 256;
  const size_t NPC = 16 * 4096, NSC = 32 * 4096, NPN = 16 * 64, NSN = 32 * 64;
  for (size_t i = gtid; i < NPC + NSC + NPN + NSN; i += gsz) {
    if (i < NPC) {
      int bh = (int)(i >> 12), e = (int)(i & 4095);
      float C = 0.f;
      for (int c = 0; c < 64; ++c) {
        int cu = bh * 64 + c;
        p.Cst()[(size_t)cu * 4096 + e] = C;
        C = p.wcs()[cu] * C + p.U()[(size_t)cu * 4096 + e];
      }
      p.out[O_C_P + (size_t)l * (16 * 4096) + i] = C;
    } else if (i < NPC + NSC) {
      size_t j = i - NPC; int us = (int)(j >> 12), e = (int)(j & 4095); int cu = 1024 + us;
      float C = p.st_c()[(size_t)l * (32 * 4096) + j];
      p.Cst()[(size_t)cu * 4096 + e] = C;
      p.out[O_C_S + (size_t)l * (32 * 4096) + j] = p.wcs()[cu] * C + p.U()[(size_t)cu * 4096 + e];
    } else if (i < NPC + NSC + NPN) {
      size_t j = i - NPC - NSC; int bh = (int)(j >> 6), d = (int)(j & 63);
      float n = 0.f;
      for (int c = 0; c < 64; ++c) {
        int cu = bh * 64 + c;
        p.nst()[(size_t)cu * 64 + d] = n;
        n = p.wcs()[cu] * n + p.un()[(size_t)cu * 64 + d];
      }
      p.out[O_N_P + (size_t)l * (16 * 64) + j] = n;
    } else {
      size_t j = i - NPC - NSC - NPN; int us = (int)(j >> 6), d = (int)(j & 63); int cu = 1024 + us;
      float n = p.st_n()[(size_t)l * (32 * 64) + j];
      p.nst()[(size_t)cu * 64 + d] = n;
      p.out[O_N_S + (size_t)l * (32 * 64) + j] = p.wcs()[cu] * n + p.un()[(size_t)cu * 64 + d];
    }
  }
}

__device__ __forceinline__ void ph_mlout(const Params& p, int l, char* smem, int bid, int nblk) {
  const int tid = tid_opaque();
  float* s_q = reinterpret_cast<float*>(smem);
  float* s_k = s_q + 64 * 65;
  float* s_v = s_k + 64 * 65;
  float* s_C = s_v + 4096;
  float* s_F = s_C + 4096;
  float* s_a = s_F + 64;
  float* s_mt = s_a + 64;
  float* s_iw = s_mt + 64;
  float* s_n = s_iw + 64;
  float* s_den = s_n + 64;
  for (int cu = bid; cu < NCU_UNITS; cu += nblk) {
    int token0, h; cu_decode(cu, token0, h);
    const float m0 = p.mst()[cu];
    __syncthreads();
    for (int i = tid; i < 1024; i += 256) {
      int s = i >> 4, d4 = (i & 15) * 4;
      const int t = token0 + s;
      float4 q4 = *reinterpret_cast<const float4*>(p.qm() + (size_t)t * 256 + h * 64 + d4);
      float4 k4 = *reinterpret_cast<const float4*>(p.km() + (size_t)t * 256 + h * 64 + d4);
      float4 v4 = *reinterpret_cast<const float4*>(p.P5() + (size_t)t * 1280 + 256 + h * 64 + d4);
      float4 c4 = *reinterpret_cast<const float4*>(p.Cst() + (size_t)cu * 4096 + s * 64 + d4);
      s_q[s * 65 + d4] = q4.x; s_q[s * 65 + d4 + 1] = q4.y; s_q[s * 65 + d4 + 2] = q4.z; s_q[s * 65 + d4 + 3] = q4.w;
      s_k[s * 65 + d4] = k4.x; s_k[s * 65 + d4 + 1] = k4.y; s_k[s * 65 + d4 + 2] = k4.z; s_k[s * 65 + d4 + 3] = k4.w;
      *reinterpret_cast<float4*>(s_v + s * 64 + d4) = v4;
      *reinterpret_cast<float4*>(s_C + s * 64 + d4) = c4;
    }
    if (tid < 64) {
      const int t = token0 + tid;
      float F = p.Fc()[(size_t)t * 4 + h], g = p.ig()[(size_t)t * 4 + h];
      s_F[tid] = F; s_a[tid] = g - F;
      s_n[tid] = p.nst()[(size_t)cu * 64 + tid];
    }
    __syncthreads();
    if (tid < 64) {
      float pm = -1e30f;
      for (int s = 0; s <= tid; ++s) pm = fmaxf(pm, s_a[s]);
      float F = s_F[tid];
      float mt = F + fmaxf(m0, pm);
      s_mt[tid] = mt;
      s_iw[tid] = expf(F + m0 - mt);
    }
    __syncthreads();
    const int lane = tid & 63, w = tid >> 6, ti = w >> 1, tj = w & 1;
    const int ty = tid >> 4, tx = tid & 15;
    {
      f32x16 accS; zero16(accS);
      mfma32_f32<64>(accS, s_q + ti * 32 * 65, 65, 1, s_k + tj * 32 * 65, 1, 65, lane);
      __syncthreads();
      const int s = tj * 32 + (lane & 31);
      const float as = s_a[s];
#pragma unroll
      for (int r = 0; r < 16; ++r) {
        const int t = ti * 32 + (r & 3) + 8 * (r >> 2) + 4 * (lane >> 5);
        s_k[t * 65 + s] = (s <= t) ? accS[r] * expf(s_F[t] + as - s_mt[t]) : 0.f;
      }
    }
    __syncthreads();
    if (tid < 64) {
      float den = 0.f, qn = 0.f;
      for (int s = 0; s < 64; ++s) { den += s_k[tid * 65 + s]; qn += s_q[tid * 65 + s] * s_n[s]; }
      s_den[tid] = den + s_iw[tid] * qn;
    }
    {
      f32x16 accN, accC; zero16(accN); zero16(accC);
      mfma32_f32<64>(accN, s_k + ti * 32 * 65, 65, 1, s_v + tj * 32, 64, 1, lane);
      mfma32_f32<64>(accC, s_q + ti * 32 * 65, 65, 1, s_C + tj * 32, 64, 1, lane);
      __syncthreads();
#pragma unroll
      for (int r = 0; r < 16; ++r) {
        const int t = ti * 32 + (r & 3) + 8 * (r >> 2) + 4 * (lane >> 5);
        s_q[t * 65 + tj * 32 + (lane & 31)] = accN[r] + s_iw[t] * accC[r];
      }
    }
    __syncthreads();
#pragma unroll
    for (int i = 0; i < 4; ++i) {
      const int t = ty * 4 + i;
      const float dn = fmaxf(fabsf(s_den[t]), expf(-s_mt[t]));
      float hv[4]; float ss = 0.f;
#pragma unroll
      for (int j = 0; j < 4; ++j) { hv[j] = s_q[t * 65 + tx * 4 + j] / dn; ss += hv[j] * hv[j]; }
      ss = row16_sum(ss);
      const float rn = rsqrtf(ss * (1.f / 64.f) + EPS);
      const int ch = h * 64 + tx * 4;
      const size_t tg = (size_t)(token0 + t);
      float4 g4 = *reinterpret_cast<const float4*>(p.ml_norm_g() + l * 256 + ch);
      float4 k4 = *reinterpret_cast<const float4*>(p.ml_skip() + l * 256 + ch);
      float4 c4 = *reinterpret_cast<const float4*>(p.cc() + tg * 256 + ch);
      float4 o4 = *reinterpret_cast<const float4*>(p.P5() + tg * 1280 + 512 + ch);
      float r0 = (hv[0] * rn * g4.x + k4.x * c4.x) * sigmoidf_(o4.x);
      float r1 = (hv[1] * rn * g4.y + k4.y * c4.y) * sigmoidf_(o4.y);
      float r2 = (hv[2] * rn * g4.z + k4.z * c4.z) * sigmoidf_(o4.z);
      float r3 = (hv[3] * rn * g4.w + k4.w * c4.w) * sigmoidf_(o4.w);
      *reinterpret_cast<uint2*>(p.xn() + tg * 1024 + 512 + ch) = make_uint2(pack2(r0, r1), pack2(r2, r3));
    }
  }
}

__device__ __forceinline__ void ph_cmlp(const Params& p, int l, char* smem, const WorkQ& wq, int item) {
  const int tid = tid_opaque(), lane = tid & 63, w = tid >> 6;
  float* s_vg = reinterpret_cast<float*>(smem);
  float* s_ws = s_vg + 128 * 64;
  float* s_r = s_ws + 128 * 33;
  for (; item < 1056 + 264 * 4 + 544; item = wq_next(wq)) {
    const int u = item - (1056 + 264 * 4);
    const int g = u & 3, ci = u >> 2;
    const bool samp = ci >= 128;
    const int L = samp ? 64 : 128;
    const int token0 = samp ? NPROMPT + (ci - 128) * 64 : ci * 128;
    __syncthreads();
    for (int r = w; r < L; r += 4) {
      float4 v = *reinterpret_cast<const float4*>(p.P5() + (size_t)(token0 + r) * 1280 + 1024 + lane * 4);
      float ss = v.x * v.x + v.y * v.y + v.z * v.z + v.w * v.w;
      ss = wave_sum(ss);
      if (lane == 0) s_r[r] = rsqrtf(ss * (1.f / 256.f) + EPS);
    }
    __syncthreads();
    for (int i = tid; i < L * 16; i += 256) {
      int s = i >> 4, d4 = (i & 15) * 4;
      float4 v = *reinterpret_cast<const float4*>(p.P5() + (size_t)(token0 + s) * 1280 + 1024 + g * 64 + d4);
      float4 gn = *reinterpret_cast<const float4*>(p.cm_norm_g() + l * 256 + g * 64 + d4);
      float r = s_r[s];
      float4 o = make_float4(v.x * r * gn.x, v.y * r * gn.y, v.z * r * gn.z, v.w * r * gn.w);
      *reinterpret_cast<float4*>(s_vg + s * 64 + d4) = o;
      if (samp) {
        int ts = token0 - NPROMPT + s;
        *reinterpret_cast<float4*>(p.out + O_CMV_S + (size_t)l * (512 * 256) + (size_t)ts * 256 + g * 64 + d4) = o;
      }
    }
    const int rtA = (w < 2) ? 3 : 2, rtB = (w < 2) ? 0 : 1, ct = w & 1;
    const int nrt = L >> 5;
    f32x16 accA, accB; zero16(accA); zero16(accB);
    const float* wsg = p.cm_ws() + (size_t)(l * 4 + g) * 128 * 128;
    for (int s0 = 0; s0 < L; s0 += 32) {
      __syncthreads();
      for (int i = tid; i < L * 32; i += 256) {
        int t = i >> 5, ss = i & 31;
        s_ws[t * 33 + ss] = (s0 + ss <= t) ? wsg[t * 128 + s0 + ss] : 0.f;
      }
      __syncthreads();
      const int c = s0 >> 5;
      if (rtA < nrt && c <= rtA) mfma32_f32<32>(accA, s_ws + rtA * 32 * 33, 33, 1, s_vg + s0 * 64 + ct * 32, 64, 1, lane);
      if (rtB < nrt && c <= rtB) mfma32_f32<32>(accB, s_ws + rtB * 32 * 33, 33, 1, s_vg + s0 * 64 + ct * 32, 64, 1, lane);
    }
    __syncthreads();
#pragma unroll
    for (int r = 0; r < 16; ++r) {
      const int tr = (r & 3) + 8 * (r >> 2) + 4 * (lane >> 5);
      if (rtA < nrt) s_vg[(rtA * 32 + tr) * 64 + ct * 32 + (lane & 31)] = accA[r];
      if (rtB < nrt) s_vg[(rtB * 32 + tr) * 64 + ct * 32 + (lane & 31)] = accB[r];
    }
    __syncthreads();
    {
      const int ty = tid >> 4, tx = tid & 15;
      if (ty * 8 < L) {
#pragma unroll
        for (int i = 0; i < 8; ++i) {
          const int t = ty * 8 + i;
          const float bb = p.cm_b()[(l * 4 + g) * 128 + t];
          const size_t tg = (size_t)(token0 + t);
          float4 a4 = *reinterpret_cast<const float4*>(s_vg + t * 64 + tx * 4);
          float4 u4 = *reinterpret_cast<const float4*>(p.P5() + tg * 1280 + 768 + g * 64 + tx * 4);
          *reinterpret_cast<uint2*>(p.xn() + tg * 1024 + 768 + g * 64 + tx * 4) =
              make_uint2(pack2(u4.x * (a4.x + bb), u4.y * (a4.y + bb)), pack2(u4.z * (a4.z + bb), u4.w * (a4.w + bb)));
        }
      }
    }
  }
}

__device__ __forceinline__ void ph_topk(const Params& p, int l, char* smem, int bid, int nblk) {
  const int tid = tid_opaque(), lane = tid & 63, w = tid >> 6;
  float* s_tile = reinterpret_cast<float*>(smem) + w * (64 * 33);
  int* s_list = reinterpret_cast<int*>(smem + 4 * 64 * 33 * 4) + w * (2 * 16 * 64);
  float* s_ss = reinterpret_cast<float*>(smem + 4 * 64 * 33 * 4 + 4 * 2 * 16 * 64 * 4) + w * 64;
  for (int u = bid * 4 + w; u < 264 * 8; u += nblk * 4) {
    const int tg = u >> 3, h = u & 7;
    const int t0 = tg * 64;
    {
      const float4 pp = *reinterpret_cast<const float4*>(p.ssp() + (size_t)(t0 + lane) * 32 + h * 4);
      s_ss[lane] = pp.x + pp.y + pp.z + pp.w;
    }
    int L1[16], L2[16];
#pragma unroll
    for (int j = 0; j < 16; ++j) { L1[j] = (int)0x80000000; L2[j] = (int)0x80000000; }
#pragma unroll
    for (int c = 0; c < 2; ++c) {
      const int4* la = reinterpret_cast<const int4*>(p.tl() + (((size_t)(t0 + lane) * 16 + h * 2 + c) * 2) * 16);
      int A[16], B[16];
#pragma unroll
      for (int q = 0; q < 4; ++q) {
        const int4 a = la[q], b = la[4 + q];
        A[4 * q] = a.x; A[4 * q + 1] = a.y; A[4 * q + 2] = a.z; A[4 * q + 3] = a.w;
        B[4 * q] = b.x; B[4 * q + 1] = b.y; B[4 * q + 2] = b.z; B[4 * q + 3] = b.w;
      }
#pragma unroll
      for (int j = 0; j < 16; ++j) INS16(A, B[j])
#pragma unroll
      for (int j = 0; j < 16; ++j) { if (c == 0) L1[j] = A[j]; else L2[j] = A[j]; }
    }
#pragma unroll
    for (int j = 0; j < 16; ++j) { s_list[(0 * 16 + j) * 64 + lane] = 127 - (L1[j] & 127); s_list[(1 * 16 + j) * 64 + lane] = 127 - (L2[j] & 127); }
    float v1[16], v2[16];
#pragma unroll
    for (int j = 0; j < 16; ++j) { v1[j] = mono_val(L1[j] & ~127); v2[j] = mono_val(L2[j] & ~127); }
    int LC[16];
#pragma unroll
    for (int j = 0; j < 16; ++j) LC[j] = (int)0x80000000;
#pragma unroll
    for (int i = 0; i < 16; ++i)
#pragma unroll
      for (int j = 0; j < 16; ++j)
        if ((i + 1) * (j + 1) <= 16) {
          int key = (mono_key(v1[i] + v2[j]) & ~255) | (255 - (i * 16 + j));
          INS16(LC, key)
        }
    const float scale = rsqrtf(s_ss[lane] * (1.f / 256.f) + EPS);
    float vs[16]; float den = 0.f;
    const float top = mono_val(LC[0] & ~255);
#pragma unroll
    for (int k = 0; k < 16; ++k) { vs[k] = __expf((mono_val(LC[k] & ~255) - top) * scale); den += vs[k]; }
    const float inv = 1.f / den;
    const size_t ob = (size_t)(t0 + lane) * 128 + h * 16;
#pragma unroll
    for (int k4 = 0; k4 < 4; ++k4) {
      int ee[4]; float gg[4], su[4];
#pragma unroll
      for (int q = 0; q < 4; ++q) {
        int k = k4 * 4 + q;
        int ci = 255 - (LC[k] & 255);
        int i1 = s_list[(0 * 16 + (ci >> 4)) * 64 + lane];
        int i2 = s_list[(1 * 16 + (ci & 15)) * 64 + lane];
        ee[q] = i1 * 128 + i2;
        gg[q] = vs[k] * inv * p.vs()[l * 16384 + ee[q]];
        su[q] = p.us()[l * 16384 + ee[q]];
      }
      *reinterpret_cast<int4*>(p.eidx() + ob + k4 * 4) = make_int4(ee[0], ee[1], ee[2], ee[3]);
      *reinterpret_cast<float4*>(p.egate() + ob + k4 * 4) = make_float4(gg[0], gg[1], gg[2], gg[3]);
      *reinterpret_cast<float4*>(p.esu() + ob + k4 * 4) = make_float4(su[0], su[1], su[2], su[3]);
    }
  }
}

__device__ __forceinline__ float dot16_fp8(const float* xf, uint4 u) {
  f32x2 a0 = __builtin_amdgcn_cvt_pk_f32_fp8(u.x, false), a1 = __builtin_amdgcn_cvt_pk_f32_fp8(u.x, true);
  f32x2 a2 = __builtin_amdgcn_cvt_pk_f32_fp8(u.y, false), a3 = __builtin_amdgcn_cvt_pk_f32_fp8(u.y, true);
  f32x2 a4 = __builtin_amdgcn_cvt_pk_f32_fp8(u.z, false), a5 = __builtin_amdgcn_cvt_pk_f32_fp8(u.z, true);
  f32x2 a6 = __builtin_amdgcn_cvt_pk_f32_fp8(u.w, false), a7 = __builtin_amdgcn_cvt_pk_f32_fp8(u.w, true);
  float s0 = xf[0] * a0.x, s1 = xf[1] * a0.y;
  s0 = fmaf(xf[2], a1.x, s0); s1 = fmaf(xf[3], a1.y, s1);
  s0 = fmaf(xf[4], a2.x, s0); s1 = fmaf(xf[5], a2.y, s1);
  s0 = fmaf(xf[6], a3.x, s0); s1 = fmaf(xf[7], a3.y, s1);
  s0 = fmaf(xf[8], a4.x, s0); s1 = fmaf(xf[9], a4.y, s1);
  s0 = fmaf(xf[10], a5.x, s0); s1 = fmaf(xf[11], a5.y, s1);
  s0 = fmaf(xf[12], a6.x, s0); s1 = fmaf(xf[13], a6.y, s1);
  s0 = fmaf(xf[14], a7.x, s0); s1 = fmaf(xf[15], a7.y, s1);
  return s0 + s1;
}
__device__ __forceinline__ void axpy16_fp8(float* y, float wgt, uint4 v) {
  f32x2 a0 = __builtin_amdgcn_cvt_pk_f32_fp8(v.x, false), a1 = __builtin_amdgcn_cvt_pk_f32_fp8(v.x, true);
  f32x2 a2 = __builtin_amdgcn_cvt_pk_f32_fp8(v.y, false), a3 = __builtin_amdgcn_cvt_pk_f32_fp8(v.y, true);
  f32x2 a4 = __builtin_amdgcn_cvt_pk_f32_fp8(v.z, false), a5 = __builtin_amdgcn_cvt_pk_f32_fp8(v.z, true);
  f32x2 a6 = __builtin_amdgcn_cvt_pk_f32_fp8(v.w, false), a7 = __builtin_amdgcn_cvt_pk_f32_fp8(v.w, true);
  y[0] = fmaf(wgt, a0.x, y[0]); y[1] = fmaf(wgt, a0.y, y[1]); y[2] = fmaf(wgt, a1.x, y[2]); y[3] = fmaf(wgt, a1.y, y[3]);
  y[4] = fmaf(wgt, a2.x, y[4]); y[5] = fmaf(wgt, a2.y, y[5]); y[6] = fmaf(wgt, a3.x, y[6]); y[7] = fmaf(wgt, a3.y, y[7]);
  y[8] = fmaf(wgt, a4.x, y[8]); y[9] = fmaf(wgt, a4.y, y[9]); y[10] = fmaf(wgt, a5.x, y[10]); y[11] = fmaf(wgt, a5.y, y[11]);
  y[12] = fmaf(wgt, a6.x, y[12]); y[13] = fmaf(wgt, a6.y, y[13]); y[14] = fmaf(wgt, a7.x, y[14]); y[15] = fmaf(wgt, a7.y, y[15]);
}

template <bool DRY>
__device__ __forceinline__ void ph_gather(const Params& p, int l, int bid, int nblk) {
  const int lane = tid_opaque() & 63, w = tid_opaque() >> 6;
  const unsigned char* u8 = p.ub8() + (size_t)l * 16384 * 1024;
  const unsigned char* v8 = p.vb8() + (size_t)l * 16384 * 1024;
  const unsigned loff = (unsigned)lane * 16u;
  for (int t = bid * 4 + w; t < NTOK; t += nblk * 4) {
    float xf[16];
    {
      const uint4 xa = *reinterpret_cast<const uint4*>(p.xn() + (size_t)t * 1024 + lane * 16);
      const uint4 xb = *reinterpret_cast<const uint4*>(p.xn() + (size_t)t * 1024 + lane * 16 + 8);
      xf[0] = bf_lo(xa.x); xf[1] = bf_hi(xa.x); xf[2] = bf_lo(xa.y); xf[3] = bf_hi(xa.y);
      xf[4] = bf_lo(xa.z); xf[5] = bf_hi(xa.z); xf[6] = bf_lo(xa.w); xf[7] = bf_hi(xa.w);
      xf[8] = bf_lo(xb.x); xf[9] = bf_hi(xb.x); xf[10] = bf_lo(xb.y); xf[11] = bf_hi(xb.y);
      xf[12] = bf_lo(xb.z); xf[13] = bf_hi(xb.z); xf[14] = bf_lo(xb.w); xf[15] = bf_hi(xb.w);
    }
    const int e_lo = p.eidx()[(size_t)t * 128 + lane], e_hi = p.eidx()[(size_t)t * 128 + 64 + lane];
    const float g_lo = p.egate()[(size_t)t * 128 + lane], g_hi = p.egate()[(size_t)t * 128 + 64 + lane];
    const float s_lo = p.esu()[(size_t)t * 128 + lane], s_hi = p.esu()[(size_t)t * 128 + 64 + lane];
    float y[16];
#pragma unroll
    for (int i = 0; i < 16; ++i) y[i] = 0.f;
#pragma unroll 1
    for (int k0 = 0; k0 < 128; k0 += 8) {
      uint4 ur[8], vr[8];
#pragma unroll
      for (int q = 0; q < 8; ++q) {
        const int kk = (k0 & 63) + q;
        const int e = (k0 < 64) ? __builtin_amdgcn_readlane(e_lo, kk) : __builtin_amdgcn_readlane(e_hi, kk);
        ur[q] = *reinterpret_cast<const uint4*>(u8 + (size_t)e * 1024 + loff);
        vr[q] = *reinterpret_cast<const uint4*>(v8 + (size_t)e * 1024 + loff);
      }
#pragma unroll
      for (int q = 0; q < 8; ++q) {
        const int kk = (k0 & 63) + q;
        const float gt = __int_as_float((k0 < 64) ? __builtin_amdgcn_readlane(__float_as_int(g_lo), kk) : __builtin_amdgcn_readlane(__float_as_int(g_hi), kk));
        const float su = __int_as_float((k0 < 64) ? __builtin_amdgcn_readlane(__float_as_int(s_lo), kk) : __builtin_amdgcn_readlane(__float_as_int(s_hi), kk));
        float d = wave_sum(dot16_fp8(xf, ur[q])) * su;
        const float wgt = gt * gelu_exact(d);
        axpy16_fp8(y, wgt, vr[q]);
      }
    }
    if (DRY) {
#pragma unroll
      for (int i = 0; i < 16; ++i) asm volatile("" ::"v"(y[i]));
      continue;
    }
    float* xr = p.x() + (size_t)t * 1024 + lane * 16;
#pragma unroll
    for (int j = 0; j < 4; ++j) {
      float4 a = reinterpret_cast<float4*>(xr)[j];
      a.x += y[4 * j]; a.y += y[4 * j + 1]; a.z += y[4 * j + 2]; a.w += y[4 * j + 3];
      reinterpret_cast<float4*>(xr)[j] = a;
    }
  }
}

enum { PH_PREP = 0, PH_NORM1, PH_GEMM_IN, PH_ATTN, PH_MLCONV, PH_MCHAIN, PH_MLU, PH_MLSCAN, PH_MLOUT, PH_CMLP,
       PH_GEMM_OUT, PH_NORM2, PH_GEMM_PQ, PH_GEMM_SC, PH_TOPK, PH_GATHER, PH_FINAL };

__device__ __forceinline__ Params phase_params(const Params& kp, bool with_inputs) {
  Params q;
  size_t z = 0;
  asm volatile("" : "+s"(z));
  q.out = kp.out + z;
  q.ws = kp.ws + z;
  q.in[0] = kp.in[0] + z;
  q.in[1] = kp.in[1] + z;
  if (with_inputs) {
#pragma unroll
    for (int i = 2; i < 30; ++i) q.in[i] = kp.in[i] + z;
  }
  return q;
}


#define GT 4
typedef __attribute__((ext_vector_type(4))) float f32x4;

__device__ __forceinline__ float dot16_fp8v(const f32x2* x2, uint4 u) {
  f32x2 acc = x2[0] * __builtin_amdgcn_cvt_pk_f32_fp8(u.x, false);
  acc += x2[1] * __builtin_amdgcn_cvt_pk_f32_fp8(u.x, true);
  acc += x2[2] * __builtin_amdgcn_cvt_pk_f32_fp8(u.y, false);
  acc += x2[3] * __builtin_amdgcn_cvt_pk_f32_fp8(u.y, true);
  acc += x2[4] * __builtin_amdgcn_cvt_pk_f32_fp8(u.z, false);
  acc += x2[5] * __builtin_amdgcn_cvt_pk_f32_fp8(u.z, true);
  acc += x2[6] * __builtin_amdgcn_cvt_pk_f32_fp8(u.w, false);
  acc += x2[7] * __builtin_amdgcn_cvt_pk_f32_fp8(u.w, true);
  return acc.x + acc.y;
}
__device__ __forceinline__ void axpy16_fp8v(f32x2* y2, float wgt, uint4 v) {
  const f32x2 w2 = {wgt, wgt};
  y2[0] += w2 * __builtin_amdgcn_cvt_pk_f32_fp8(v.x, false);
  y2[1] += w2 * __builtin_amdgcn_cvt_pk_f32_fp8(v.x, true);
  y2[2] += w2 * __builtin_amdgcn_cvt_pk_f32_fp8(v.y, false);
  y2[3] += w2 * __builtin_amdgcn_cvt_pk_f32_fp8(v.y, true);
  y2[4] += w2 * __builtin_amdgcn_cvt_pk_f32_fp8(v.z, false);
  y2[5] += w2 * __builtin_amdgcn_cvt_pk_f32_fp8(v.z, true);
  y2[6] += w2 * __builtin_amdgcn_cvt_pk_f32_fp8(v.w, false);
  y2[7] += w2 * __builtin_amdgcn_cvt_pk_f32_fp8(v.w, true);
}

struct GU { uint4 ur[4]; f32x4 su; };
struct GV { uint4 vr[4]; f32x4 gt; };
#define GREC 384
__device__ __forceinline__ void gload_u(GU& U, const float* rec, int i4, const unsigned char* u8, unsigned loff) {
  const f32x4 ev = *reinterpret_cast<const f32x4*>(rec + i4);
  U.su = *reinterpret_cast<const f32x4*>(rec + 256 + i4);
  const int e0 = __builtin_amdgcn_readfirstlane(__float_as_int(ev.x)), e1 = __builtin_amdgcn_readfirstlane(__float_as_int(ev.y));
  const int e2 = __builtin_amdgcn_readfirstlane(__float_as_int(ev.z)), e3 = __builtin_amdgcn_readfirstlane(__float_as_int(ev.w));
  U.ur[0] = *reinterpret_cast<const uint4*>(u8 + (size_t)e0 * 1024 + loff);
  U.ur[1] = *reinterpret_cast<const uint4*>(u8 + (size_t)e1 * 1024 + loff);
  U.ur[2] = *reinterpret_cast<const uint4*>(u8 + (size_t)e2 * 1024 + loff);
  U.ur[3] = *reinterpret_cast<const uint4*>(u8 + (size_t)e3 * 1024 + loff);
}
__device__ __forceinline__ void gload_v(GV& V, const float* rec, int i4, const unsigned char* v8, unsigned loff) {
  const f32x4 ev = *reinterpret_cast<const f32x4*>(rec + i4);
  V.gt = *reinterpret_cast<const f32x4*>(rec + 128 + i4);
  const int e0 = __builtin_amdgcn_readfirstlane(__float_as_int(ev.x)), e1 = __builtin_amdgcn_readfirstlane(__float_as_int(ev.y));
  const int e2 = __builtin_amdgcn_readfirstlane(__float_as_int(ev.z)), e3 = __builtin_amdgcn_readfirstlane(__float_as_int(ev.w));
  V.vr[0] = *reinterpret_cast<const uint4*>(v8 + (size_t)e0 * 1024 + loff);
  V.vr[1] = *reinterpret_cast<const uint4*>(v8 + (size_t)e1 * 1024 + loff);
  V.vr[2] = *reinterpret_cast<const uint4*>(v8 + (size_t)e2 * 1024 + loff);
  V.vr[3] = *reinterpret_cast<const uint4*>(v8 + (size_t)e3 * 1024 + loff);
}
__device__ __forceinline__ float gelu_as(float z) {
  const float x = fabsf(z) * 0.70710678118654752f;
  const float t = __builtin_amdgcn_rcpf(fmaf(0.3275911f, x, 1.f));
  float pl = fmaf(1.061405429f, t, -1.453152027f);
  pl = fmaf(pl, t, 1.421413741f); pl = fmaf(pl, t, -0.284496736f); pl = fmaf(pl, t, 0.254829592f);
  const float e = __builtin_amdgcn_exp2f(-x * x * LOG2E);
  const float erfa = 1.f - pl * t * e;
  return 0.5f * z + 0.5f * fabsf(z) * erfa;
}
template <int PAT>
__device__ __forceinline__ float swz_f(float v) { return __int_as_float(__builtin_amdgcn_ds_swizzle(__float_as_int(v), PAT)); }

__device__ __forceinline__ void gstep2(GU& UA, GV& VA, GU& UB, GV& VB, const uint4* xlA, const uint4* xlB, f32x2* yA, f32x2* yB,
                                       const float* recA, const float* recB, int ci4, const float* nxtA, const float* nxtB, int ni4,
                                       const unsigned char* u8, const unsigned char* v8, unsigned loff, int lane) {
  float d[8];
  {
    f32x2 x2[8];
    const uint4 xa = xlA[0], xb = xlA[1];
    x2[0] = f32x2{bf_lo(xa.x), bf_hi(xa.x)}; x2[1] = f32x2{bf_lo(xa.y), bf_hi(xa.y)};
    x2[2] = f32x2{bf_lo(xa.z), bf_hi(xa.z)}; x2[3] = f32x2{bf_lo(xa.w), bf_hi(xa.w)};
    x2[4] = f32x2{bf_lo(xb.x), bf_hi(xb.x)}; x2[5] = f32x2{bf_lo(xb.y), bf_hi(xb.y)};
    x2[6] = f32x2{bf_lo(xb.z), bf_hi(xb.z)}; x2[7] = f32x2{bf_lo(xb.w), bf_hi(xb.w)};
#pragma unroll
    for (int q = 0; q < 4; ++q) d[q] = dot16_fp8v(x2, UA.ur[q]);
  }
  gload_u(UA, nxtA, ni4, u8, loff);
  {
    f32x2 x2[8];
    const uint4 xa = xlB[0], xb = xlB[1];
    x2[0] = f32x2{bf_lo(xa.x), bf_hi(xa.x)}; x2[1] = f32x2{bf_lo(xa.y), bf_hi(xa.y)};
    x2[2] = f32x2{bf_lo(xa.z), bf_hi(xa.z)}; x2[3] = f32x2{bf_lo(xa.w), bf_hi(xa.w)};
    x2[4] = f32x2{bf_lo(xb.x), bf_hi(xb.x)}; x2[5] = f32x2{bf_lo(xb.y), bf_hi(xb.y)};
    x2[6] = f32x2{bf_lo(xb.z), bf_hi(xb.z)}; x2[7] = f32x2{bf_lo(xb.w), bf_hi(xb.w)};
#pragma unroll
    for (int q = 0; q < 4; ++q) d[4 + q] = dot16_fp8v(x2, UB.ur[q]);
  }
  gload_u(UB, nxtB, ni4, u8, loff);
  const bool b0 = lane & 1, b1 = lane & 2, b2 = lane & 4;
  float a[4];
#pragma unroll
  for (int j = 0; j < 4; ++j) {
    const float keep = b0 ? d[4 + j] : d[j], send = b0 ? d[j] : d[4 + j];
    a[j] = keep + dpp_f<0xB1>(send);
  }
  float c2[2];
#pragma unroll
  for (int j = 0; j < 2; ++j) {
    const float keep = b1 ? a[2 + j] : a[j], send = b1 ? a[j] : a[2 + j];
    c2[j] = keep + dpp_f<0x4E>(send);
  }
  float tot;
  {
    const float keep = b2 ? c2[1] : c2[0], send = b2 ? c2[0] : c2[1];
    tot = keep + swz_f<0x101F>(send);
  }
  tot += swz_f<0x201F>(tot);
  tot = swap32_sum(swap16_sum(tot));
  const int pq = ((lane >> 1) & 1) * 2 + ((lane >> 2) & 1);
  const float* rl = (b0 ? recB : recA) + ci4 + pq;
  const float z = tot * rl[256];
  const float wv = rl[128] * gelu_as(z);
#pragma unroll
  for (int q = 0; q < 4; ++q) {
    const int ln = ((q >> 1) & 1) * 2 + (q & 1) * 4;
    const float wa = __int_as_float(__builtin_amdgcn_readlane(__float_as_int(wv), ln));
    const float wb = __int_as_float(__builtin_amdgcn_readlane(__float_as_int(wv), ln + 1));
    axpy16_fp8v(yA, wa, VA.vr[q]);
    axpy16_fp8v(yB, wb, VB.vr[q]);
  }
  gload_v(VA, nxtA, ni4, v8, loff);
  gload_v(VB, nxtB, ni4, v8, loff);
}

__device__ __forceinline__ void gstep(GU& U, GV& V, const uint4* xl, f32x2* y2, const float* nrec, int ni4,
                                      const unsigned char* u8, const unsigned char* v8, unsigned loff, int lane) {
  f32x2 x2[8];
  {
    const uint4 xa = xl[0], xb = xl[1];
    x2[0] = f32x2{bf_lo(xa.x), bf_hi(xa.x)}; x2[1] = f32x2{bf_lo(xa.y), bf_hi(xa.y)};
    x2[2] = f32x2{bf_lo(xa.z), bf_hi(xa.z)}; x2[3] = f32x2{bf_lo(xa.w), bf_hi(xa.w)};
    x2[4] = f32x2{bf_lo(xb.x), bf_hi(xb.x)}; x2[5] = f32x2{bf_lo(xb.y), bf_hi(xb.y)};
    x2[6] = f32x2{bf_lo(xb.z), bf_hi(xb.z)}; x2[7] = f32x2{bf_lo(xb.w), bf_hi(xb.w)};
  }
  float d[4], su[4];
#pragma unroll
  for (int q = 0; q < 4; ++q) { d[q] = dot16_fp8v(x2, U.ur[q]); su[q] = U.su[q]; }
  gload_u(U, nrec, ni4, u8, loff);
#pragma unroll
  for (int q = 0; q < 4; ++q) d[q] = wave_sum(d[q]) * su[q];
  float dv = d[0]; dv = (lane == 1) ? d[1] : dv; dv = (lane == 2) ? d[2] : dv; dv = (lane == 3) ? d[3] : dv;
  const float av = gelu_as(dv);
#pragma unroll
  for (int q = 0; q < 4; ++q) {
    const float act = __int_as_float(__builtin_amdgcn_readlane(__float_as_int(av), q));
    axpy16_fp8v(y2, V.gt[q] * act, V.vr[q]);
  }
  gload_v(V, nrec, ni4, v8, loff);
}

__device__ __forceinline__ void gsort_token(const Params& p, int t, float* rec, int lane) {
  const int e0 = p.eidx()[(size_t)t * 128 + lane], e1 = p.eidx()[(size_t)t * 128 + 64 + lane];
  const float g0 = p.egate()[(size_t)t * 128 + lane], g1 = p.egate()[(size_t)t * 128 + 64 + lane];
  const float q0 = p.esu()[(size_t)t * 128 + lane], q1 = p.esu()[(size_t)t * 128 + 64 + lane];
  int base = 0;
#pragma unroll 4
  for (int s = 0; s < 16; ++s) {
    const unsigned long long m0 = __ballot((e0 >> 10) == s), m1 = __ballot((e1 >> 10) == s);
    const int c0 = __popcll(m0), c1 = __popcll(m1);
    const int p0 = base + (int)__builtin_amdgcn_mbcnt_hi((unsigned)(m0 >> 32), __builtin_amdgcn_mbcnt_lo((unsigned)m0, 0));
    const int p1 = base + c0 + (int)__builtin_amdgcn_mbcnt_hi((unsigned)(m1 >> 32), __builtin_amdgcn_mbcnt_lo((unsigned)m1, 0));
    if ((e0 >> 10) == s) { rec[p0] = __int_as_float(e0); rec[128 + p0] = g0; rec[256 + p0] = q0; }
    if ((e1 >> 10) == s) { rec[p1] = __int_as_float(e1); rec[128 + p1] = g1; rec[256 + p1] = q1; }
    base += c0 + c1;
  }
}
__device__ __forceinline__ void gload_x(const Params& p, int t, uint4* xl, int lane) {
  xl[0] = *reinterpret_cast<const uint4*>(p.xn() + (size_t)t * 1024 + lane * 16);
  xl[1] = *reinterpret_cast<const uint4*>(p.xn() + (size_t)t * 1024 + lane * 16 + 8);
}
template <bool LAST>
__device__ __forceinline__ void gstore_x(const Params& p, int l, int t, const f32x2* y2, int lane) {
  float* xr = p.x() + (size_t)t * 1024 + lane * 16;
  float4 a[4];
  float ss = 0.f;
#pragma unroll
  for (int j = 0; j < 4; ++j) {
    a[j] = reinterpret_cast<float4*>(xr)[j];
    a[j].x += y2[2 * j].x; a[j].y += y2[2 * j].y; a[j].z += y2[2 * j + 1].x; a[j].w += y2[2 * j + 1].y;
    ss += a[j].x * a[j].x + a[j].y * a[j].y + a[j].z * a[j].z + a[j].w * a[j].w;
  }
  ss = wave_sum(ss);
  const float r = rsqrtf(ss * (1.f / 1024.f) + EPS);
  if (LAST) {
    const float* g = p.final_g() + lane * 16;
    float* o = ((t < NPROMPT) ? p.out + O_Y_P + (size_t)t * 1024 : p.out + O_Y_S + (size_t)(t - NPROMPT) * 1024) + lane * 16;
#pragma unroll
    for (int j = 0; j < 4; ++j) {
      const float4 gv = reinterpret_cast<const float4*>(g)[j];
      reinterpret_cast<float4*>(o)[j] = make_float4(a[j].x * r * gv.x, a[j].y * r * gv.y, a[j].z * r * gv.z, a[j].w * r * gv.w);
    }
  } else {
    const float* g = p.norm1_g() + (l + 1) * 1024 + lane * 16;
#pragma unroll
    for (int j = 0; j < 4; ++j) {
      reinterpret_cast<float4*>(xr)[j] = a[j];
      const float4 gv = reinterpret_cast<const float4*>(g)[j];
      a[j].x *= r * gv.x; a[j].y *= r * gv.y; a[j].z *= r * gv.z; a[j].w *= r * gv.w;
    }
    uint4* o = reinterpret_cast<uint4*>(p.xn() + (size_t)t * 1024 + lane * 16);
    o[0] = make_uint4(pack2(a[0].x, a[0].y), pack2(a[0].z, a[0].w), pack2(a[1].x, a[1].y), pack2(a[1].z, a[1].w));
    o[1] = make_uint4(pack2(a[2].x, a[2].y), pack2(a[2].z, a[2].w), pack2(a[3].x, a[3].y), pack2(a[3].z, a[3].w));
    float pre[8];
#pragma unroll
    for (int i = 0; i < 8; ++i) {
      const float4* wr = reinterpret_cast<const float4*>(p.wg() + ((size_t)(l + 1) * 8 + i) * 1024 + lane * 16);
      float s = 0.f;
#pragma unroll
      for (int j = 0; j < 4; ++j) {
        const float4 wv = wr[j];
        s += a[j].x * wv.x + a[j].y * wv.y + a[j].z * wv.z + a[j].w * wv.w;
      }
      pre[i] = wave_sum(s);
    }
    if (lane < 4) {
      float ai = pre[0]; ai = lane == 1 ? pre[1] : ai; ai = lane == 2 ? pre[2] : ai; ai = lane == 3 ? pre[3] : ai;
      float f = pre[4]; f = lane == 1 ? pre[5] : f; f = lane == 2 ? pre[6] : f; f = lane == 3 ? pre[7] : f;
      p.ig()[(size_t)t * 4 + lane] = ai + p.ml_gate_b()[(l + 1) * 8 + lane];
      const float z = f + p.ml_gate_b()[(l + 1) * 8 + 4 + lane];
      p.lf()[(size_t)t * 4 + lane] = fminf(z, 0.f) - log1pf(expf(-fabsf(z)));
    }
  }
}

template <bool LAST>
__device__ __forceinline__ void ph_gather2(const Params& p, int l, char* smem, int bid, int nblk) {
  const int tid = tid_opaque(), lane = tid & 63, w = tid >> 6;
  const unsigned char* u8 = p.ub8() + (size_t)l * 16384 * 1024;
  const unsigned char* v8 = p.vb8() + (size_t)l * 16384 * 1024;
  const unsigned loff = (unsigned)lane * 16u;
  float* rec = reinterpret_cast<float*>(smem) + w * (GT * GREC);
  uint4* xl = reinterpret_cast<uint4*>(smem + 4 * GT * GREC * 4) + (w * GT * 64 + lane) * 2;
  const int rot = (bid & 7) * 4;
  const int nwaves = nblk * 4, wg = bid * 4 + w;
  const int nfull = (NTOK / (nwaves * GT)) * nwaves;
  for (int grp = wg; grp < nfull; grp += nwaves) {
    const int t0 = grp * GT;
    int lane_s = lane; asm volatile("" : "+v"(lane_s));
#pragma unroll 1
    for (int ti = 0; ti < GT; ++ti) {
      gload_x(p, t0 + ti, xl + ti * 128, lane_s);
      gsort_token(p, t0 + ti, rec + ti * GREC, lane_s);
    }
    f32x2 y2[GT][8];
#pragma unroll
    for (int ti = 0; ti < GT; ++ti)
#pragma unroll
      for (int i = 0; i < 8; ++i) y2[ti][i] = f32x2{0.f, 0.f};
    GU U0, U1; GV V0, V1;
    gload_u(U0, rec, (rot & 31) * 4, u8, loff); gload_v(V0, rec, (rot & 31) * 4, v8, loff);
    gload_u(U1, rec + GREC, (rot & 31) * 4, u8, loff); gload_v(V1, rec + GREC, (rot & 31) * 4, v8, loff);
#pragma unroll 1
    for (int b = 0; b < 32; ++b) {
      const int bo = ((b + rot) & 31) * 4, bn = ((b + 1 + rot) & 31) * 4;
      gstep2(U0, V0, U1, V1, xl, xl + 128, y2[0], y2[1], rec, rec + GREC, bo, rec + 2 * GREC, rec + 3 * GREC, bo, u8, v8, loff, lane);
      __builtin_amdgcn_sched_barrier(0);
      gstep2(U0, V0, U1, V1, xl + 256, xl + 384, y2[2], y2[3], rec + 2 * GREC, rec + 3 * GREC, bo, rec, rec + GREC, bn, u8, v8, loff, lane);
      __builtin_amdgcn_sched_barrier(0);
    }
    int lane_e = lane; asm volatile("" : "+v"(lane_e));
#pragma unroll
    for (int ti = 0; ti < GT; ++ti) gstore_x<LAST>(p, l, t0 + ti, y2[ti], lane_e);
  }
  float* ysum = reinterpret_cast<float*>(smem + 4 * GT * GREC * 4 + 4 * GT * 2048);
  for (int t = nfull * GT + bid; t < NTOK; t += nblk) {
    f32x2 y2[8];
    gload_x(p, t, xl, lane);
#pragma unroll
    for (int i = 0; i < 8; ++i) y2[i] = f32x2{0.f, 0.f};
    gsort_token(p, t, rec, lane);
    GU U; GV V;
    gload_u(U, rec, (w * 8) * 4, u8, loff);
    gload_v(V, rec, (w * 8) * 4, v8, loff);
#pragma unroll 1
    for (int b = 0; b < 8; ++b) gstep(U, V, xl, y2, rec, (w * 8 + ((b + 1) & 7)) * 4, u8, v8, loff, lane);
    __syncthreads();
#pragma unroll
    for (int i = 0; i < 8; ++i) { ysum[w * 1024 + lane * 16 + 2 * i] = y2[i].x; ysum[w * 1024 + lane * 16 + 2 * i + 1] = y2[i].y; }
    __syncthreads();
    if (w == 0) {
#pragma unroll
      for (int i = 0; i < 8; ++i) {
        y2[i].x += ysum[1024 + lane * 16 + 2 * i] + ysum[2048 + lane * 16 + 2 * i] + ysum[3072 + lane * 16 + 2 * i];
        y2[i].y += ysum[1024 + lane * 16 + 2 * i + 1] + ysum[2048 + lane * 16 + 2 * i + 1] + ysum[3072 + lane * 16 + 2 * i + 1];
      }
      gstore_x<LAST>(p, l, t, y2, lane);
    }
  }
}

#define XB_TMO      128
#define XB_XCNT(j)  (256  + 64 * (j))
#define XB_XSUB(j)  (1280 + 64 * (j))
#define XB_XGEN(j)  (2304 + 64 * (j))
#define XB_TOP      3328
#define XB_TOPGEN   3392
#define XCD_BAR_WORDS 3456
#define XB_SPIN_CAP (1u << 22)
__device__ __forceinline__ unsigned xb_ld(unsigned* p)              { return __hip_atomic_load(p, __ATOMIC_RELAXED, __HIP_MEMORY_SCOPE_AGENT); }
__device__ __forceinline__ unsigned xb_add(unsigned* p, unsigned v) { return __hip_atomic_fetch_add(p, v, __ATOMIC_RELAXED, __HIP_MEMORY_SCOPE_AGENT); }
__device__ __forceinline__ unsigned xb_xcc_id() { return (unsigned)__builtin_amdgcn_s_getreg((3 << 11) | 20) & 0xFu; }
#define XB_SPIN(cond, bar) do { unsigned _sp = 0; while (cond) { __builtin_amdgcn_s_sleep(1); \
    if ((++_sp & 255u) == 0u) { if (xb_ld(&(bar)[XB_TMO])) break; if (_sp > XB_SPIN_CAP) { atomicAdd(&(bar)[XB_TMO], 1u); break; } } } } while (0)

struct XcdBarrier { unsigned* bar; unsigned x; volatile LAS unsigned* st; };

__device__ __forceinline__ XcdBarrier xcd_barrier_post(unsigned* bar, volatile LAS unsigned* st) {
  XcdBarrier b; b.bar = bar; b.x = xb_xcc_id(); b.st = st;
  if (threadIdx.x == 0) (void)xb_add(&bar[XB_XCNT(b.x)], 1u);
  return b;
}
__device__ __forceinline__ void xcd_barrier_complete(unsigned* bar, unsigned x, unsigned& nloc, unsigned& nx) {
  const unsigned G = gridDim.x * gridDim.y * gridDim.z;
  unsigned sum, cnt, mine, sp = 0u;
  for (;;) {
    sum = 0u; cnt = 0u; mine = 0u;
#pragma unroll
    for (unsigned j = 0; j < 16; ++j) { const unsigned c = xb_ld(&bar[XB_XCNT(j)]); sum += c; cnt += (c > 0u) ? 1u : 0u; mine = (j == x) ? c : mine; }
    if (sum == G) break;
    __builtin_amdgcn_s_sleep(1);
    if ((++sp & 255u) == 0u) { if (xb_ld(&bar[XB_TMO])) break; if (sp > XB_SPIN_CAP) { atomicAdd(&bar[XB_TMO], 1u); break; } }
  }
  nloc = mine > 0u ? mine : 1u; nx = cnt > 0u ? cnt : 1u;
}
__device__ __forceinline__ void xcd_barrier(const XcdBarrier& b) {
  asm volatile("s_waitcnt vmcnt(0)" ::: "memory");
  __syncthreads();
  if (threadIdx.x == 0) {
    unsigned* bar = b.bar;
    __builtin_amdgcn_s_waitcnt(0);
    unsigned nloc = b.st[0], nx = b.st[1];
    if (nloc == 0u) { xcd_barrier_complete(bar, b.x, nloc, nx); b.st[0] = nloc; b.st[1] = nx; }
    const unsigned old = xb_add(&bar[XB_XSUB(b.x)], 1u);
    const unsigned gen = old / nloc;
    if (old + 1u == (gen + 1u) * nloc) {
      __builtin_amdgcn_fence(__ATOMIC_RELEASE, "agent");
      asm volatile("s_waitcnt vmcnt(0)" ::: "memory");
      const unsigned og = xb_add(&bar[XB_TOP], 1u);
      const unsigned tg = og / nx;
      if (og + 1u == (tg + 1u) * nx) xb_add(&bar[XB_TOPGEN], 1u);
      else XB_SPIN(xb_ld(&bar[XB_TOPGEN]) == tg, bar);
      __builtin_amdgcn_fence(__ATOMIC_ACQUIRE, "agent");
      xb_add(&bar[XB_XGEN(b.x)], 1u);
      asm volatile("s_waitcnt vmcnt(0)" ::: "memory");
    } else {
      XB_SPIN(xb_ld(&bar[XB_XGEN(b.x)]) == gen, bar);
      __builtin_amdgcn_fence(__ATOMIC_ACQUIRE, "agent");
      asm volatile("s_waitcnt vmcnt(0)" ::: "memory");
    }
  }
  __syncthreads();
}

#define GSYNC() xcd_barrier(xb)
#define PP(wi) phase_params(p, wi)
#define BN bid_opaque(bid), nblk_opaque(nblk)

template <int L>
__device__ __forceinline__ void layer_phases(const Params& p, char* smem, const XcdBarrier& xb, int bid, int nblk) {
  if (L == 0) {
  ph_rmsnorm<0>(PP(false), L, BN);
#if PROBE == 11
  GSYNC();
  ph_rmsnorm<0>(PP(false), L, BN);
#endif
  GSYNC();
  }
  ph_gemm<EPI_WIN>(PP(false), L, smem, BN);
#if PROBE == 1
  GSYNC();
  ph_gemm<EPI_WIN>(PP(false), L, smem, BN);
#endif
  GSYNC();
  {
    const Params q = PP(false);
    WorkQ wq; wq.cnt = reinterpret_cast<unsigned*>(q.ws) + 8 + L; wq.slot = reinterpret_cast<volatile int*>(smem + SMEM_BYTES - 8);
    int item = ph_attn(q, L, smem, wq);
    item = ph_mlconv(PP(false), L, smem, wq, item);
    ph_cmlp(PP(false), L, smem, wq, item);
  }
  GSYNC();
  ph_mlU(PP(false), L, smem, BN);
#if PROBE == 9 || PROBE == 20
  GSYNC();
  ph_mlU(PP(false), L, smem, BN);
#endif
  GSYNC();
  ph_mlscan(PP(false), L, BN);
#if PROBE == 10 || PROBE == 20
  GSYNC();
  ph_mlscan(PP(false), L, BN);
#endif
  GSYNC();
  ph_mlout(PP(false), L, smem, BN);
#if PROBE == 6 || PROBE == 20
  GSYNC();
  ph_mlout(PP(false), L, smem, BN);
#endif
  GSYNC();
  ph_gemm<EPI_WOUT>(PP(false), L, smem, BN);
  GSYNC();
  ph_rmsnorm<1>(PP(false), L, BN);
  GSYNC();
  ph_gemm<EPI_PQ>(PP(false), L, smem, BN);
#if PROBE == 2
  GSYNC();
  ph_gemm<EPI_PQ>(PP(false), L, smem, BN);
#endif
  GSYNC();
  ph_topk(PP(false), L, smem, BN);
#if PROBE == 5
  GSYNC();
  ph_topk(PP(false), L, smem, BN);
#endif
  GSYNC();
  ph_gather2<(L == 1)>(PP(false), L, smem, BN);
  GSYNC();
}

__global__ void __launch_bounds__(256, 2) mega_kernel(Params p) {
  __shared__ __attribute__((aligned(16))) char smem[SMEM_BYTES];
  __shared__ uint4 xb_words;
  cg::grid_group grid = cg::this_grid();
  const int bid = blockIdx.x, nblk = gridDim.x;
  if (threadIdx.x == 0) xb_words = make_uint4(0u, 0u, 0u, 0u);
  __syncthreads();
  XcdBarrier xb = xcd_barrier_post(reinterpret_cast<unsigned*>(p.ws), (volatile LAS unsigned*)&xb_words);
  grid.sync();
  ph_prep(PP(true), smem, BN);
#if PROBE == 12
  GSYNC();
  ph_prep(PP(true), smem, BN);
#endif
  GSYNC();
  layer_phases<0>(p, smem, xb, bid, nblk);
  layer_phases<1>(p, smem, xb, bid, nblk);
}

static inline size_t align_up(size_t v, size_t a) { return (v + a - 1) / a * a; }

extern "C" void kernel_launch(void* const* d_in, const int* in_sizes, int n_in, void* d_out, int out_size, void* d_ws,
                              size_t ws_size, hipStream_t stream) {
  Params p{};
  for (int i = 0; i < 30; ++i) p.in[i] = reinterpret_cast<const float*>(d_in[i]);
  p.out = reinterpret_cast<float*>(d_out);
  p.ws = reinterpret_cast<char*>(d_ws);
  if (WS_NEED > ws_size) { fprintf(stderr, "workspace too small: need %zu have %zu\n", (size_t)WS_NEED, ws_size); return; }
  static int grid_blocks = 0;
  if (!grid_blocks) {
    int dev = 0, cus = 0, per_cu = 0;
    hipGetDevice(&dev);
    hipDeviceGetAttribute(&cus, hipDeviceAttributeMultiprocessorCount, dev);
    hipOccupancyMaxActiveBlocksPerMultiprocessor(&per_cu, mega_kernel, 256, 0);
    if (per_cu > 2) per_cu = 2;
    if (per_cu < 1) per_cu = 1;
    grid_blocks = cus * per_cu;
  }
  hipMemsetAsync(d_ws, 0, 16384, stream);
  void* args[] = {&p};
  hipError_t e = hipLaunchCooperativeKernel((void*)mega_kernel, dim3(grid_blocks), dim3(256), args, 0, stream);
  if (e != hipSuccess) fprintf(stderr, "cooperative launch failed: %s (grid %d)\n", hipGetErrorString(e), grid_blocks);
}
```

Measured before the change: 2.908 ms.

## Overlap PEER table fp8 quantization with layer-0 attention via work queue

Moves the PEER u/v table fp8 quantization out of the prep phase and interleaves it as every third work-queue slot during the layer-0 attention phase, so it fills idle CU time instead of running as a serial pre-pass. It also replaces serial prefix-max and row-sum loops in the mLSTM output phase with wave-parallel shuffle/DPP reductions, and adds readfirstlane on wave indices so they stay scalar. It removes a global LUT load in attention. The work-queue offset bookkeeping adds complexity and risks load imbalance or ordering errors if the ub8/vb8 tables are read before the interleaved quantization completes.

```diff
diff --git a/kernel.hip b/kernel.hip
--- a/kernel.hip
+++ b/kernel.hip
@@ -193,6 +193,10 @@
 __device__ __forceinline__ float bf_hi(unsigned u) { return __uint_as_float(u & 0xFFFF0000u); }
 __device__ __forceinline__ float gelu_exact(float x) { return 0.5f * x * (1.f + erff(x * 0.70710678118654752f)); }
 __device__ __forceinline__ float sigmoidf_(float x) { return 1.f / (1.f + __expf(-x)); }
+__device__ __forceinline__ float shfl_up_l(float v, int d, int lane) {
+  const int src = lane >= d ? lane - d : lane;
+  return __int_as_float(__builtin_amdgcn_ds_bpermute(src << 2, __float_as_int(v)));
+}
 template <int CTRL>
 __device__ __forceinline__ float dpp_f(float v) {
   return __builtin_bit_cast(float, __builtin_amdgcn_update_dpp(0, __builtin_bit_cast(int, v), CTRL, 0xf, 0xf, true));
@@ -277,6 +281,29 @@
   return ret + b;
 }
 
+__device__ __forceinline__ void prep_table_rows(const Params& p, int r0, int r1, int lane, int wv) {
+  for (int r = r0 + wv; r < r1; r += 4) {
+    const int tab = r >> 15, row = r & 32767;
+    const float* src = (tab == 0 ? p.peer_u() : p.peer_v()) + (size_t)row * 1024 + lane * 16;
+    float4 f0 = reinterpret_cast<const float4*>(src)[0], f1 = reinterpret_cast<const float4*>(src)[1];
+    float4 f2 = reinterpret_cast<const float4*>(src)[2], f3 = reinterpret_cast<const float4*>(src)[3];
+    float am = fmaxf(fmaxf(fmaxf(fabsf(f0.x), fabsf(f0.y)), fmaxf(fabsf(f0.z), fabsf(f0.w))),
+                     fmaxf(fmaxf(fabsf(f1.x), fabsf(f1.y)), fmaxf(fabsf(f1.z), fabsf(f1.w))));
+    am = fmaxf(am, fmaxf(fmaxf(fmaxf(fabsf(f2.x), fabsf(f2.y)), fmaxf(fabsf(f2.z), fabsf(f2.w))),
+                         fmaxf(fmaxf(fabsf(f3.x), fabsf(f3.y)), fmaxf(fabsf(f3.z), fabsf(f3.w)))));
+    am = wave_max(am);
+    const float sc = am > 0.f ? 224.f / am : 1.f;
+    int w0 = 0, w1 = 0, w2 = 0, w3 = 0;
+    w0 = __builtin_amdgcn_cvt_pk_fp8_f32(f0.x * sc, f0.y * sc, w0, false); w0 = __builtin_amdgcn_cvt_pk_fp8_f32(f0.z * sc, f0.w * sc, w0, true);
+    w1 = __builtin_amdgcn_cvt_pk_fp8_f32(f1.x * sc, f1.y * sc, w1, false); w1 = __builtin_amdgcn_cvt_pk_fp8_f32(f1.z * sc, f1.w * sc, w1, true);
+    w2 = __builtin_amdgcn_cvt_pk_fp8_f32(f2.x * sc, f2.y * sc, w2, false); w2 = __builtin_amdgcn_cvt_pk_fp8_f32(f2.z * sc, f2.w * sc, w2, true);
+    w3 = __builtin_amdgcn_cvt_pk_fp8_f32(f3.x * sc, f3.y * sc, w3, false); w3 = __builtin_amdgcn_cvt_pk_fp8_f32(f3.z * sc, f3.w * sc, w3, true);
+    unsigned char* dst = (tab == 0 ? p.ub8() : p.vb8()) + (size_t)row * 1024 + lane * 16;
+    *reinterpret_cast<uint4*>(dst) = make_uint4((unsigned)w0, (unsigned)w1, (unsigned)w2, (unsigned)w3);
+    if (lane == 0) (tab == 0 ? p.us() : p.vs())[row] = am > 0.f ? am * (1.f / 224.f) : 1.f;
+  }
+}
+
 __device__ __forceinline__ void ph_prep(const Params& p, char* smem, int bid, int nblk) {
   const int tid = tid_opaque();
   float* tile = reinterpret_cast<float*>(smem);
@@ -322,29 +349,6 @@
     __syncthreads();
   }
   const size_t gtid = (size_t)bid * 256 + tid, gsz = (size_t)nblk * 256;
-  {
-    const int lane = tid & 63, wv = tid >> 6;
-    for (int r = bid * 4 + wv; r < 2 * 32768; r += nblk * 4) {
-      const int tab = r >> 15, row = r & 32767;
-      const float* src = (tab == 0 ? p.peer_u() : p.peer_v()) + (size_t)row * 1024 + lane * 16;
-      float4 f0 = reinterpret_cast<const float4*>(src)[0], f1 = reinterpret_cast<const float4*>(src)[1];
-      float4 f2 = reinterpret_cast<const float4*>(src)[2], f3 = reinterpret_cast<const float4*>(src)[3];
-      float am = fmaxf(fmaxf(fmaxf(fabsf(f0.x), fabsf(f0.y)), fmaxf(fabsf(f0.z), fabsf(f0.w))),
-                       fmaxf(fmaxf(fabsf(f1.x), fabsf(f1.y)), fmaxf(fabsf(f1.z), fabsf(f1.w))));
-      am = fmaxf(am, fmaxf(fmaxf(fmaxf(fabsf(f2.x), fabsf(f2.y)), fmaxf(fabsf(f2.z), fabsf(f2.w))),
-                           fmaxf(fmaxf(fabsf(f3.x), fabsf(f3.y)), fmaxf(fabsf(f3.z), fabsf(f3.w)))));
-      am = wave_max(am);
-      const float sc = am > 0.f ? 224.f / am : 1.f;
-      int w0 = 0, w1 = 0, w2 = 0, w3 = 0;
-      w0 = __builtin_amdgcn_cvt_pk_fp8_f32(f0.x * sc, f0.y * sc, w0, false); w0 = __builtin_amdgcn_cvt_pk_fp8_f32(f0.z * sc, f0.w * sc, w0, true);
-      w1 = __builtin_amdgcn_cvt_pk_fp8_f32(f1.x * sc, f1.y * sc, w1, false); w1 = __builtin_amdgcn_cvt_pk_fp8_f32(f1.z * sc, f1.w * sc, w1, true);
-      w2 = __builtin_amdgcn_cvt_pk_fp8_f32(f2.x * sc, f2.y * sc, w2, false); w2 = __builtin_amdgcn_cvt_pk_fp8_f32(f2.z * sc, f2.w * sc, w2, true);
-      w3 = __builtin_amdgcn_cvt_pk_fp8_f32(f3.x * sc, f3.y * sc, w3, false); w3 = __builtin_amdgcn_cvt_pk_fp8_f32(f3.z * sc, f3.w * sc, w3, true);
-      unsigned char* dst = (tab == 0 ? p.ub8() : p.vb8()) + (size_t)row * 1024 + lane * 16;
-      *reinterpret_cast<uint4*>(dst) = make_uint4((unsigned)w0, (unsigned)w1, (unsigned)w2, (unsigned)w3);
-      if (lane == 0) (tab == 0 ? p.us() : p.vs())[row] = am > 0.f ? am * (1.f / 224.f) : 1.f;
-    }
-  }
   {
     const size_t n8 = (size_t)2 * 16 * 128 * 128 / 8;
     for (size_t i = gtid; i < n8; i += gsz) {
@@ -404,7 +408,7 @@
 
 template <int MODE>
 __device__ __forceinline__ void ph_rmsnorm(const Params& p, int l, int bid, int nblk) {
-  const int lane = tid_opaque() & 63, w = tid_opaque() >> 6;
+  const int lane = tid_opaque() & 63, w = __builtin_amdgcn_readfirstlane(tid_opaque() >> 6);
   const float* g = (MODE == 0) ? p.norm1_g() + l * 1024 : (MODE == 1 ? p.norm2_g() + l * 1024 : p.final_g());
   float4 gv[4];
 #pragma unroll
@@ -495,7 +499,7 @@
   else if (EPI == EPI_PQ) { A = p.xn(); lda = 1024; Bt = p.wt_pq() + (size_t)l * 2048 * 1024; ldb = 1024; }
   else { A = p.qp(); lda = 2048; Bt = p.keysb() + (size_t)l * 16 * 128 * 128; ldb = 128; }
 
-  const int tid = tid_opaque(), lane = tid & 63, w = tid >> 6;
+  const int tid = tid_opaque(), lane = tid & 63, w = __builtin_amdgcn_readfirstlane(tid >> 6);
   const int wm = w >> 1, wn = w & 1, lr = lane & 31, lh = lane >> 5;
   char* sA = smem;
   char* sB = smem + 32768;
@@ -733,24 +737,34 @@
   }
 }
 
-struct WorkQ { unsigned* cnt; volatile int* slot; };
+struct WorkQ { unsigned* cnt; volatile int* slot; int off; };
 __device__ __forceinline__ int wq_next(const WorkQ& q) {
   __syncthreads();
   if (threadIdx.x == 0) *q.slot = (int)__hip_atomic_fetch_add(q.cnt, 1u, __ATOMIC_RELAXED, __HIP_MEMORY_SCOPE_AGENT);
   __syncthreads();
-  return __builtin_amdgcn_readfirstlane(*q.slot);
-}
-
+  return __builtin_amdgcn_readfirstlane(*q.slot) - q.off;
+}
+
+template <bool CONV>
 __device__ __forceinline__ int ph_attn(const Params& p, int l, char* smem, const WorkQ& wq) {
-  const int tid = tid_opaque(), lane = tid & 63, w = tid >> 6;
+  const int tid = tid_opaque(), lane = tid & 63, w = __builtin_amdgcn_readfirstlane(tid >> 6);
   const int c = w >> 1, qhalf = w & 1, lr = lane & 31, lh = lane >> 5;
   float* sLut = reinterpret_cast<float*>(smem + 65536);
   float* sO2 = reinterpret_cast<float*>(smem);
   const float lam = p.lam()[l];
   const float lam_init = 0.8f - 0.6f * expf(-0.3f * (float)l);
 
-  int uu;
-  for (uu = wq_next(wq); uu < 1056; uu = wq_next(wq)) {
+  constexpr int NSLOT = CONV ? 1584 : 1056;
+  int slot, uu;
+  for (slot = wq_next(wq); slot < NSLOT; slot = wq_next(wq)) {
+    if (CONV) {
+      if (slot % 3 == 2) {
+        const int ch = slot / 3, r0 = ch * 125;
+        prep_table_rows(p, r0, (r0 + 125 < 65536) ? r0 + 125 : 65536, lane, w);
+        continue;
+      }
+      uu = (slot / 3) * 2 + (slot % 3);
+    } else uu = slot;
     int b, h, qc, S, qrow0; const bf16_t *Kbase, *Vbase;
     bool samp = false; int u2 = uu;
     if (uu >= 752 && uu < 784) samp = true; else if (uu >= 784) u2 = uu - 32;
@@ -781,7 +795,6 @@
 #pragma unroll
       for (int r = 0; r < 16; ++r) o[d][r] = 0.f;
     float m_run = -1e30f, l_run = 0.f;
-    const float c15 = p.lut()[h * 256];
 
     const char* Kt = reinterpret_cast<const char*>(Kbase);
     const char* Vb = reinterpret_cast<const char*>(Vbase);
@@ -833,7 +846,7 @@
           vfa[k2][d] = as_bf16x8(*reinterpret_cast<const uint4*>(sV + row * 128 + pc * 16));
         }
       __builtin_amdgcn_sched_barrier(0);
-      float boff = c15;
+      float boff = sLut[0];
       if (kt >= qc - 2) {
         const int base = (kt - qc) * 64 - (qhalf * 32 + lr) + 191 + 4 * lh;
 #pragma unroll
@@ -892,7 +905,7 @@
       ATTN_PV(vfa[0], 3)
       __syncthreads();
     }
-    int lane_e = lane; asm volatile("" : "+v"(lane_e));
+    int lane_e = (int)__builtin_amdgcn_mbcnt_hi(~0u, __builtin_amdgcn_mbcnt_lo(~0u, 0u)); asm volatile("" : "+v"(lane_e));
     const int lr_e = lane_e & 31, lh_e = lane_e >> 5;
     float lt = swap32_sum(l_run);
     float inv = 1.f / lt;
@@ -929,7 +942,7 @@
         }
     }
   }
-  return uu;
+  return slot - NSLOT + 1056;
 }
 
 template <int K>
@@ -995,7 +1008,7 @@
     }
     __syncthreads();
     {
-      const int lane = tid & 63, w = tid >> 6, ti = w >> 1, tj = w & 1;
+      const int lane = tid & 63, w = __builtin_amdgcn_readfirstlane(tid >> 6), ti = w >> 1, tj = w & 1;
       f32x16 aq, ak; zero16(aq); zero16(ak);
       mfma32_f32<64>(aq, s_cc + ti * 32 * 65, 65, 1, s_wq + tj * 32, 64, 1, lane);
       mfma32_f32<64>(ak, s_cc + ti * 32 * 65, 65, 1, s_wk + tj * 32, 64, 1, lane);
@@ -1011,8 +1024,8 @@
         const float lfv = p.lf()[(size_t)t * 4 + h], igv = p.ig()[(size_t)t * 4 + h];
         float F = lfv;
 #pragma unroll
-        for (int d = 1; d < 64; d <<= 1) { float n = __shfl_up(F, d); if (lane >= d) F += n; }
-        const float FL = __shfl(F, 63);
+        for (int d = 1; d < 64; d <<= 1) { float n = shfl_up_l(F, d, lane); if (lane >= d) F += n; }
+        const float FL = __int_as_float(__builtin_amdgcn_readlane(__float_as_int(F), 63));
         const float mx = wave_max(FL - F + igv);
         p.Fc()[(size_t)t * 4 + h] = F;
         if (lane == 0) {
@@ -1032,7 +1045,7 @@
 
 __device__ __forceinline__ void ph_mlU(const Params& p, int l, char* smem, int bid, int nblk) {
   const int tid = tid_opaque();
-  const int lane = tid & 63, w = tid >> 6, ti = w >> 1, tj = w & 1;
+  const int lane = tid & 63, w = __builtin_amdgcn_readfirstlane(tid >> 6), ti = w >> 1, tj = w & 1;
   float* s_k = reinterpret_cast<float*>(smem);
   float* s_v = s_k + 4096;
   for (int cu = bid; cu < NCU_UNITS; cu += nblk) {
@@ -1132,6 +1145,8 @@
   float* s_iw = s_mt + 64;
   float* s_n = s_iw + 64;
   float* s_den = s_n + 64;
+  float* s_denp = s_den + 64;
+  float* s_qn = s_denp + 128;
   for (int cu = bid; cu < NCU_UNITS; cu += nblk) {
     int token0, h; cu_decode(cu, token0, h);
     const float m0 = p.mst()[cu];
@@ -1156,15 +1171,16 @@
     }
     __syncthreads();
     if (tid < 64) {
-      float pm = -1e30f;
-      for (int s = 0; s <= tid; ++s) pm = fmaxf(pm, s_a[s]);
+      float pm = s_a[tid];
+#pragma unroll
+      for (int d = 1; d < 64; d <<= 1) { const float o = shfl_up_l(pm, d, tid); if (tid >= d) pm = fmaxf(pm, o); }
       float F = s_F[tid];
       float mt = F + fmaxf(m0, pm);
       s_mt[tid] = mt;
       s_iw[tid] = expf(F + m0 - mt);
     }
     __syncthreads();
-    const int lane = tid & 63, w = tid >> 6, ti = w >> 1, tj = w & 1;
+    const int lane = tid & 63, w = __builtin_amdgcn_readfirstlane(tid >> 6), ti = w >> 1, tj = w & 1;
     const int ty = tid >> 4, tx = tid & 15;
     {
       f32x16 accS; zero16(accS);
@@ -1175,15 +1191,22 @@
 #pragma unroll
       for (int r = 0; r < 16; ++r) {
         const int t = ti * 32 + (r & 3) + 8 * (r >> 2) + 4 * (lane >> 5);
-        s_k[t * 65 + s] = (s <= t) ? accS[r] * expf(s_F[t] + as - s_mt[t]) : 0.f;
-      }
-    }
-    __syncthreads();
-    if (tid < 64) {
-      float den = 0.f, qn = 0.f;
-      for (int s = 0; s < 64; ++s) { den += s_k[tid * 65 + s]; qn += s_q[tid * 65 + s] * s_n[s]; }
-      s_den[tid] = den + s_iw[tid] * qn;
-    }
+        const float sw = (s <= t) ? accS[r] * expf(s_F[t] + as - s_mt[t]) : 0.f;
+        s_k[t * 65 + s] = sw;
+        const float rsum = swap16_sum(row16_sum(sw));
+        if ((lane & 31) == 0) s_denp[tj * 64 + t] = rsum;
+      }
+    }
+    {
+      const int t = tid >> 2, part = tid & 3;
+      float qn = 0.f;
+#pragma unroll
+      for (int d = 0; d < 16; ++d) qn += s_q[t * 65 + part * 16 + d] * s_n[part * 16 + d];
+      qn += dpp_f<0xB1>(qn); qn += dpp_f<0x4E>(qn);
+      if (part == 0) s_qn[t] = qn;
+    }
+    __syncthreads();
+    if (tid < 64) s_den[tid] = s_denp[tid] + s_denp[64 + tid] + s_iw[tid] * s_qn[tid];
     {
       f32x16 accN, accC; zero16(accN); zero16(accC);
       mfma32_f32<64>(accN, s_k + ti * 32 * 65, 65, 1, s_v + tj * 32, 64, 1, lane);
@@ -1221,7 +1244,7 @@
 }
 
 __device__ __forceinline__ void ph_cmlp(const Params& p, int l, char* smem, const WorkQ& wq, int item) {
-  const int tid = tid_opaque(), lane = tid & 63, w = tid >> 6;
+  const int tid = tid_opaque(), lane = tid & 63, w = __builtin_amdgcn_readfirstlane(tid >> 6);
   float* s_vg = reinterpret_cast<float*>(smem);
   float* s_ws = s_vg + 128 * 64;
   float* s_r = s_ws + 128 * 33;
@@ -1293,7 +1316,7 @@
 }
 
 __device__ __forceinline__ void ph_topk(const Params& p, int l, char* smem, int bid, int nblk) {
-  const int tid = tid_opaque(), lane = tid & 63, w = tid >> 6;
+  const int tid = tid_opaque(), lane = tid & 63, w = __builtin_amdgcn_readfirstlane(tid >> 6);
   float* s_tile = reinterpret_cast<float*>(smem) + w * (64 * 33);
   int* s_list = reinterpret_cast<int*>(smem + 4 * 64 * 33 * 4) + w * (2 * 16 * 64);
   float* s_ss = reinterpret_cast<float*>(smem + 4 * 64 * 33 * 4 + 4 * 2 * 16 * 64 * 4) + w * 64;
@@ -1393,7 +1416,7 @@
 
 template <bool DRY>
 __device__ __forceinline__ void ph_gather(const Params& p, int l, int bid, int nblk) {
-  const int lane = tid_opaque() & 63, w = tid_opaque() >> 6;
+  const int lane = tid_opaque() & 63, w = __builtin_amdgcn_readfirstlane(tid_opaque() >> 6);
   const unsigned char* u8 = p.ub8() + (size_t)l * 16384 * 1024;
   const unsigned char* v8 = p.vb8() + (size_t)l * 16384 * 1024;
   const unsigned loff = (unsigned)lane * 16u;
@@ -1451,7 +1474,7 @@
 enum { PH_PREP = 0, PH_NORM1, PH_GEMM_IN, PH_ATTN, PH_MLCONV, PH_MCHAIN, PH_MLU, PH_MLSCAN, PH_MLOUT, PH_CMLP,
        PH_GEMM_OUT, PH_NORM2, PH_GEMM_PQ, PH_GEMM_SC, PH_TOPK, PH_GATHER, PH_FINAL };
 
-__device__ __forceinline__ Params phase_params(const Params& kp, bool with_inputs) {
+__device__ __forceinline__ Params phase_params(const Params& kp, bool with_inputs, bool with_tables = false) {
   Params q;
   size_t z = 0;
   asm volatile("" : "+s"(z));
@@ -1463,6 +1486,7 @@
 #pragma unroll
     for (int i = 2; i < 30; ++i) q.in[i] = kp.in[i] + z;
   }
+  if (with_tables) { q.in[27] = kp.in[27] + z; q.in[28] = kp.in[28] + z; }
   return q;
 }
 
@@ -1692,7 +1716,7 @@
 
 template <bool LAST>
 __device__ __forceinline__ void ph_gather2(const Params& p, int l, char* smem, int bid, int nblk) {
-  const int tid = tid_opaque(), lane = tid & 63, w = tid >> 6;
+  const int tid = tid_opaque(), lane = tid & 63, w = __builtin_amdgcn_readfirstlane(tid >> 6);
   const unsigned char* u8 = p.ub8() + (size_t)l * 16384 * 1024;
   const unsigned char* v8 = p.vb8() + (size_t)l * 16384 * 1024;
   const unsigned loff = (unsigned)lane * 16u;
@@ -1841,8 +1865,9 @@
   GSYNC();
   {
     const Params q = PP(false);
-    WorkQ wq; wq.cnt = reinterpret_cast<unsigned*>(q.ws) + 8 + L; wq.slot = reinterpret_cast<volatile int*>(smem + SMEM_BYTES - 8);
-    int item = ph_attn(q, L, smem, wq);
+    WorkQ wq; wq.cnt = reinterpret_cast<unsigned*>(q.ws) + 8 + L; wq.slot = reinterpret_cast<volatile int*>(smem + SMEM_BYTES - 8); wq.off = 0;
+    int item = ph_attn<(L == 0)>(phase_params(p, false, L == 0), L, smem, wq);
+    wq.off = (L == 0) ? 528 : 0;
     item = ph_mlconv(PP(false), L, smem, wq, item);
     ph_cmlp(PP(false), L, smem, wq, item);
   }
```

New measurement: 2.871 ms. Within noise of the previous version (-1.3%).
